# Optimization experiments

Measured on AMD Instinct MI355X. Metric: run time of the kernel, lower is better.

Reference implementation:

```python
"""Two consecutive layers of a hybrid bidirectional encoder trunk.

Layer 0 (even): pre-RMSNorm -> ONE combined input projection whose columns are split into
  (A) multi-head latent attention: low-rank q latent and kv latent (each RMS-normed), per-head
      up-projections, decoupled rotary key shared by all heads, QK-norm, dense bidirectional
  (B) grouped-query attention with per-head QK-norm and 2-D axial rotary positions over the
      token grid (row = t // GRID_W, col = t % GRID_W), dense bidirectional
  both swept in 128-query blocks; head outputs concatenated -> ONE output projection -> residual.
Layer 1 (odd): pre-RMSNorm -> (C) windowed grouped-query attention (each token sees the
  tokens within +-128 of it) with a learned per-head sink logit, QK-norm and partial rotary
  (first quarter of each head's dims), computed in banded blocks -> output projection -> residual.
Every layer: pre-RMSNorm -> dense squared-ReLU MLP (hidden 4 * D_MODEL) -> residual.
Input x: (BATCH, SEQ, D_MODEL) float32. Output: (BATCH, SEQ, D_MODEL).
"""
import jax, jax.numpy as jnp
from jax import lax

D_MODEL = 2048
BATCH = 2
SEQ = 8192
DEPTH = 2

GRID_W = 64
Q_BLOCK = 128
NORM_EPS = 1e-6
ROPE_THETA = 500000.0
AXIAL_THETA = 10000.0
MLA_HEADS = 8
MLA_Q_LORA = 512
MLA_KV_LORA = 256
MLA_NOPE_DIM = 128
MLA_ROPE_DIM = 64
MLA_QK_DIM = MLA_NOPE_DIM + MLA_ROPE_DIM
MLA_V_DIM = 128
GQA_HEADS = 8
GQA_KV_HEADS = 2
GQA_HEAD_DIM = 128
SWA_HEADS = 32
SWA_KV_HEADS = 4
SWA_HEAD_DIM = 64
SWA_WINDOW = 128
SWA_ROT_DIM = SWA_HEAD_DIM // 4
D_FF = 4 * D_MODEL
EVEN_IN = MLA_Q_LORA + MLA_KV_LORA + MLA_ROPE_DIM + (GQA_HEADS + 2 * GQA_KV_HEADS) * GQA_HEAD_DIM
EVEN_OUT = MLA_HEADS * MLA_V_DIM + GQA_HEADS * GQA_HEAD_DIM
ODD_IN = (SWA_HEADS + 2 * SWA_KV_HEADS) * SWA_HEAD_DIM
ODD_OUT = SWA_HEADS * SWA_HEAD_DIM
N_EVEN = (DEPTH + 1) // 2
N_ODD = DEPTH // 2


def rms_norm(x, gain):
    xf = x.astype(jnp.float32)
    y = xf * lax.rsqrt(jnp.mean(xf * xf, axis=-1, keepdims=True) + NORM_EPS)
    return (y * gain.astype(jnp.float32)).astype(x.dtype)


def rope_table(pos, dim, theta):
    inv = jnp.float32(theta) ** (-jnp.arange(0, dim, 2, dtype=jnp.float32) / dim)
    ang = pos.astype(jnp.float32)[:, None] * inv[None, :]
    return jnp.cos(ang), jnp.sin(ang)


def apply_rope(x, cos, sin):
    half = x.shape[-1] // 2
    c = cos[None, :, None, :].astype(x.dtype)
    s = sin[None, :, None, :].astype(x.dtype)
    x1 = x[..., :half]
    x2 = x[..., half:]
    return jnp.concatenate([x1 * c - x2 * s, x2 * c + x1 * s], axis=-1)


def dense_block_attention(q, k, v, scale):
    B, S, Hq, dk = q.shape
    Hkv = k.shape[2]
    G = Hq // Hkv
    dv = v.shape[-1]
    nb = S // Q_BLOCK
    qb = jnp.swapaxes(q.reshape(B, nb, Q_BLOCK, Hkv, G, dk), 0, 1)

    def one_block(qblk):
        s = jnp.einsum('bqhgd,bkhd->bhgqk', qblk, k, preferred_element_type=jnp.float32) * scale
        p = jax.nn.softmax(s, axis=-1).astype(v.dtype)
        return jnp.einsum('bhgqk,bkhd->bqhgd', p, v)

    o = lax.map(one_block, qb)
    return jnp.swapaxes(o, 0, 1).reshape(B, S, Hq, dv)


def banded_window_attention(q, k, v, sink, scale):
    B, S, Hq, d = q.shape
    Hkv = k.shape[2]
    G = Hq // Hkv
    nb = S // Q_BLOCK
    span = Q_BLOCK + 2 * SWA_WINDOW
    pad = ((0, 0), (SWA_WINDOW, SWA_WINDOW), (0, 0), (0, 0))
    kp = jnp.pad(k, pad)
    vp = jnp.pad(v, pad)
    qb = jnp.swapaxes(q.reshape(B, nb, Q_BLOCK, Hkv, G, d), 0, 1)
    sink_b = sink.astype(jnp.float32).reshape(1, Hkv, G, 1, 1)
    offs_q = jnp.arange(Q_BLOCK)
    offs_k = jnp.arange(span) - SWA_WINDOW

    def one_block(args):
        i, qblk = args
        start = i * Q_BLOCK
        kblk = lax.dynamic_slice_in_dim(kp, start, span, axis=1)
        vblk = lax.dynamic_slice_in_dim(vp, start, span, axis=1)
        q_pos = start + offs_q
        k_pos = start + offs_k
        valid = (jnp.abs(q_pos[:, None] - k_pos[None, :]) <= SWA_WINDOW) & ((k_pos >= 0) & (k_pos < S))[None, :]
        s = jnp.einsum('bqhgd,bkhd->bhgqk', qblk, kblk, preferred_element_type=jnp.float32) * scale
        s = jnp.where(valid, s, -jnp.inf)
        m = jnp.maximum(jnp.max(s, axis=-1, keepdims=True), sink_b)
        p = jnp.exp(s - m)
        denom = jnp.sum(p, axis=-1, keepdims=True) + jnp.exp(sink_b - m)
        p = (p / denom).astype(v.dtype)
        return jnp.einsum('bhgqk,bkhd->bqhgd', p, vblk)

    o = lax.map(one_block, (jnp.arange(nb), qb))
    return jnp.swapaxes(o, 0, 1).reshape(B, S, Hq, d)


def even_mixer(h, w_in, q_lat_norm, kv_lat_norm, w_uq, w_ukv, q_norm, k_nope_norm, k_rope_norm,
               g_q_norm, g_k_norm, w_out, mla_cos, mla_sin, row_cos, row_sin, col_cos, col_sin):
    B, S, _ = h.shape
    proj = h @ w_in
    o1 = MLA_Q_LORA
    o2 = o1 + MLA_KV_LORA
    o3 = o2 + MLA_ROPE_DIM
    o4 = o3 + GQA_HEADS * GQA_HEAD_DIM
    o5 = o4 + GQA_KV_HEADS * GQA_HEAD_DIM
    c_q = proj[..., :o1]
    c_kv = proj[..., o1:o2]
    k_rope = proj[..., o2:o3]
    q_g = proj[..., o3:o4].reshape(B, S, GQA_HEADS, GQA_HEAD_DIM)
    k_g = proj[..., o4:o5].reshape(B, S, GQA_KV_HEADS, GQA_HEAD_DIM)
    v_g = proj[..., o5:].reshape(B, S, GQA_KV_HEADS, GQA_HEAD_DIM)

    q_a = (rms_norm(c_q, q_lat_norm) @ w_uq).reshape(B, S, MLA_HEADS, MLA_QK_DIM)
    q_a = rms_norm(q_a, q_norm)
    q_a = jnp.concatenate([q_a[..., :MLA_NOPE_DIM], apply_rope(q_a[..., MLA_NOPE_DIM:], mla_cos, mla_sin)], axis=-1)
    kv = (rms_norm(c_kv, kv_lat_norm) @ w_ukv).reshape(B, S, MLA_HEADS, MLA_NOPE_DIM + MLA_V_DIM)
    k_nope = rms_norm(kv[..., :MLA_NOPE_DIM], k_nope_norm)
    v_a = kv[..., MLA_NOPE_DIM:]
    k_r = apply_rope(rms_norm(k_rope, k_rope_norm)[:, :, None, :], mla_cos, mla_sin)
    k_a = jnp.concatenate([k_nope, jnp.broadcast_to(k_r, (B, S, MLA_HEADS, MLA_ROPE_DIM))], axis=-1)
    o_a = dense_block_attention(q_a, k_a, v_a, MLA_QK_DIM ** -0.5)

    half = GQA_HEAD_DIM // 2
    def axial(t):
        return jnp.concatenate([apply_rope(t[..., :half], row_cos, row_sin), apply_rope(t[..., half:], col_cos, col_sin)], axis=-1)
    q_g = axial(rms_norm(q_g, g_q_norm))
    k_g = axial(rms_norm(k_g, g_k_norm))
    o_g = dense_block_attention(q_g, k_g, v_g, GQA_HEAD_DIM ** -0.5)

    merged = jnp.concatenate([o_a.reshape(B, S, -1), o_g.reshape(B, S, -1)], axis=-1)
    return merged @ w_out


def odd_mixer(h, w_qkv, q_norm, k_norm, sink, w_out, swa_cos, swa_sin):
    B, S, _ = h.shape
    qkv = h @ w_qkv
    nq = SWA_HEADS * SWA_HEAD_DIM
    nk = SWA_KV_HEADS * SWA_HEAD_DIM
    q = rms_norm(qkv[..., :nq].reshape(B, S, SWA_HEADS, SWA_HEAD_DIM), q_norm)
    k = rms_norm(qkv[..., nq:nq + nk].reshape(B, S, SWA_KV_HEADS, SWA_HEAD_DIM), k_norm)
    v = qkv[..., nq + nk:].reshape(B, S, SWA_KV_HEADS, SWA_HEAD_DIM)
    q = jnp.concatenate([apply_rope(q[..., :SWA_ROT_DIM], swa_cos, swa_sin), q[..., SWA_ROT_DIM:]], axis=-1)
    k = jnp.concatenate([apply_rope(k[..., :SWA_ROT_DIM], swa_cos, swa_sin), k[..., SWA_ROT_DIM:]], axis=-1)
    o = banded_window_attention(q, k, v, sink, SWA_HEAD_DIM ** -0.5)
    return o.reshape(B, S, -1) @ w_out


def squared_relu_mlp(x, gain, w_up, w_down):
    h = rms_norm(x, gain) @ w_up
    return jnp.square(jax.nn.relu(h)) @ w_down


def _dense(k, shape):
    return jax.random.normal(k, shape, jnp.float32) * (shape[-2] ** -0.5)


def _gain(k, shape):
    return 1.0 + 0.02 * jax.random.normal(k, shape, jnp.float32)


def setup_inputs(seed: int = 0) -> dict:
    key = jax.random.key(seed)
    ks = jax.random.split(key, 22)
    return {
        'x': jax.random.normal(ks[0], (BATCH, SEQ, D_MODEL), jnp.float32),
        'even_norm': _gain(ks[1], (N_EVEN, D_MODEL)),
        'even_w_in': _dense(ks[2], (N_EVEN, D_MODEL, EVEN_IN)),
        'mla_q_lat_norm': _gain(ks[3], (N_EVEN, MLA_Q_LORA)),
        'mla_kv_lat_norm': _gain(ks[4], (N_EVEN, MLA_KV_LORA)),
        'mla_w_uq': _dense(ks[5], (N_EVEN, MLA_Q_LORA, MLA_HEADS * MLA_QK_DIM)),
        'mla_w_ukv': _dense(ks[6], (N_EVEN, MLA_KV_LORA, MLA_HEADS * (MLA_NOPE_DIM + MLA_V_DIM))),
        'mla_q_norm': _gain(ks[7], (N_EVEN, MLA_QK_DIM)),
        'mla_k_nope_norm': _gain(ks[8], (N_EVEN, MLA_NOPE_DIM)),
        'mla_k_rope_norm': _gain(ks[9], (N_EVEN, MLA_ROPE_DIM)),
        'gqa_q_norm': _gain(ks[10], (N_EVEN, GQA_HEAD_DIM)),
        'gqa_k_norm': _gain(ks[11], (N_EVEN, GQA_HEAD_DIM)),
        'even_w_out': _dense(ks[12], (N_EVEN, EVEN_OUT, D_MODEL)),
        'odd_norm': _gain(ks[13], (N_ODD, D_MODEL)),
        'odd_w_qkv': _dense(ks[14], (N_ODD, D_MODEL, ODD_IN)),
        'swa_q_norm': _gain(ks[15], (N_ODD, SWA_HEAD_DIM)),
        'swa_k_norm': _gain(ks[16], (N_ODD, SWA_HEAD_DIM)),
        'swa_sink': jax.random.normal(ks[17], (N_ODD, SWA_HEADS), jnp.float32),
        'odd_w_out': _dense(ks[18], (N_ODD, ODD_OUT, D_MODEL)),
        'mlp_norm': _gain(ks[19], (DEPTH, D_MODEL)),
        'mlp_w_up': _dense(ks[20], (DEPTH, D_MODEL, D_FF)),
        'mlp_w_down': _dense(ks[21], (DEPTH, D_FF, D_MODEL)),
    }


def reference(x, even_norm, even_w_in, mla_q_lat_norm, mla_kv_lat_norm, mla_w_uq, mla_w_ukv,
              mla_q_norm, mla_k_nope_norm, mla_k_rope_norm, gqa_q_norm, gqa_k_norm, even_w_out,
              odd_norm, odd_w_qkv, swa_q_norm, swa_k_norm, swa_sink, odd_w_out,
              mlp_norm, mlp_w_up, mlp_w_down):
    B, S, _ = x.shape
    rows = S // GRID_W
    pos = jnp.arange(S)
    row_pos = jnp.repeat(jnp.arange(rows), GRID_W)
    col_pos = jnp.tile(jnp.arange(GRID_W), rows)
    mla_cos, mla_sin = rope_table(pos, MLA_ROPE_DIM, ROPE_THETA)
    row_cos, row_sin = rope_table(row_pos, GQA_HEAD_DIM // 2, AXIAL_THETA)
    col_cos, col_sin = rope_table(col_pos, GQA_HEAD_DIM // 2, AXIAL_THETA)
    swa_cos, swa_sin = rope_table(pos, SWA_ROT_DIM, ROPE_THETA)
    for layer in range(DEPTH):
        i = layer // 2
        if layer % 2 == 0:
            x = x + even_mixer(rms_norm(x, even_norm[i]), even_w_in[i], mla_q_lat_norm[i], mla_kv_lat_norm[i],
                               mla_w_uq[i], mla_w_ukv[i], mla_q_norm[i], mla_k_nope_norm[i], mla_k_rope_norm[i],
                               gqa_q_norm[i], gqa_k_norm[i], even_w_out[i],
                               mla_cos, mla_sin, row_cos, row_sin, col_cos, col_sin)
        else:
            x = x + odd_mixer(rms_norm(x, odd_norm[i]), odd_w_qkv[i], swa_q_norm[i], swa_k_norm[i],
                              swa_sink[i], odd_w_out[i], swa_cos, swa_sin)
        x = x + squared_relu_mlp(x, mlp_norm[layer], mlp_w_up[layer], mlp_w_down[layer])
    return x
```

## Files before the change

### kernel.hip

```cpp
#include <hip/hip_runtime.h>
#include <hip/hip_cooperative_groups.h>
#include <cstdio>
#include <cstdint>
#include <cmath>
#include <cstring>
namespace cg = cooperative_groups;

namespace pg8 {
#define PG8_LAS __attribute__((address_space(3)))
typedef unsigned short bf16_t;
typedef short bf16x8 __attribute__((ext_vector_type(8)));
typedef float f32x4 __attribute__((ext_vector_type(4)));
typedef unsigned u32x4 __attribute__((ext_vector_type(4)));
constexpr int BM = 256, BK = 64, HALF = 128, HTB = HALF * BK * 2  , STAGE_BYTES = 8 * HTB, NXCD = 8, WGM = 8;

__host__ __device__ __forceinline__ int lds_byte(int r, int c) { const int st = (r >> 4) * 2 + (c >> 5), rr = r & 15, cc = c & 31, ob = rr * 64 + cc * 2; return st * 1024 + (ob ^ (((ob >> 9) & 1) << 5)); }
__host__ __device__ __forceinline__ void stage_rc(int b, int& R, int& C) { const int st = b / 1024, sb = b % 1024, swz = sb ^ (((sb >> 9) & 1) << 5); R = (st >> 1) * 16 + swz / 64; C = (st & 1) * 32 + (swz % 64) / 2; }
__host__ __device__ __forceinline__ int perm32(int rho) { const int n = rho >> 4, i = rho & 15; return 8 * (i >> 2) + 4 * n + (i & 3); }

struct Unit { int pm, pn; };
struct Gemm { const bf16_t* A; const bf16_t* Bt; int M, N, K; };

struct StaticOrder {
    int nM, nN, nwg, G, c;
    __host__ __device__ void init(int M, int N, int G_, int c_) { nM = M / BM; nN = N / BM; nwg = nM * nN; G = G_; c = c_; }
    __host__ __device__ bool next(int i, Unit& u) const {
        const long L = (long)i * G + c; if (L >= nwg) return false;
        int wgid = (int)L; { const int q = nwg / NXCD, r = nwg % NXCD, xcd = wgid % NXCD, off = wgid / NXCD; wgid = (xcd < r ? xcd * (q + 1) : r * (q + 1) + (xcd - r) * q) + off; }
        const int nig = WGM * nN, gid = wgid / nig, fm = gid * WGM, gsz = (nM - fm) < WGM ? (nM - fm) : WGM;
        u.pm = fm + ((wgid % nig) % gsz); u.pn = (wgid % nig) / gsz; return true;
    }
    __device__ __forceinline__ void a_ready(const Unit&) const {}
    __device__ __forceinline__ void done(const Unit&) const {}
};

__device__ __forceinline__ unsigned cvt_pk_bf16(float lo, float hi) { unsigned r; asm volatile("v_cvt_pk_bf16_f32 %0, %1, %2" : "=v"(r) : "v"(lo), "v"(hi)); return r; }
typedef float f32x2 __attribute__((ext_vector_type(2)));
__device__ __forceinline__ f32x2 gelu_pk(f32x2 v) {
    const f32x2 av = __builtin_elementwise_abs(v), d = av * 0.2316418882f + 1.0f;
    f32x2 t; t.x = __builtin_amdgcn_rcpf(d.x); t.y = __builtin_amdgcn_rcpf(d.y);
    f32x2 q = t * 0.5307027145f + (-0.7265760135f); q = q * t + 0.7107068705f; q = q * t + (-0.142248368f); q = q * t + 0.127414796f; q = q * t;
    const f32x2 s = (v * v) * (-0.72134752044f);
    f32x2 e; e.x = __builtin_amdgcn_exp2f(s.x); e.y = __builtin_amdgcn_exp2f(s.y);
    const f32x2 m = v * (q * e), r = v - m;
    f32x2 o; o.x = v.x < 0.f ? m.x : r.x; o.y = v.y < 0.f ? m.y : r.y; return o;
}

template <int ACT  > struct EpiBf16 {
    static constexpr bool PERM = true, AFTER_DRAIN = false; static_assert(ACT == 0 || ACT == 1, "EpiBf16: ACT is 0 (none) or 1 (gelu_pk)");
    bf16_t* O; int ldc; const float* bias; int split_cols; size_t split_stride; float scale0;
    __device__ __forceinline__ void operator()(const f32x4 (&acc)[2][2][4][2], const Unit& u, int wr, int wc, int fr, int fq) const {
        const int row0 = u.pm * BM + wr * 64 + fr; int colt = u.pn * BM; bf16_t* base = O;
        float sc = 1.f; if (split_cols) { const int t = colt / split_cols; base += (size_t)t * split_stride; colt -= t * split_cols; if (t == 0) sc = scale0; }
        const int col0 = colt + wc * 32 + 8 * fq, bcol0 = u.pn * BM + wc * 32 + 8 * fq;
        f32x4 bv[2][2];
#pragma unroll
        for (int bj = 0; bj < 2; ++bj)
#pragma unroll
            for (int n = 0; n < 2; ++n) bv[bj][n] = bias ? *(const f32x4*)(bias + bcol0 + bj * HALF + 4 * n) : (f32x4){0.f, 0.f, 0.f, 0.f};
#pragma unroll
        for (int ai = 0; ai < 2; ++ai)
#pragma unroll
            for (int m = 0; m < 4; ++m) { bf16_t* rowp = base + (size_t)(row0 + ai * HALF + m * 16) * ldc + col0;
#pragma unroll
                for (int bj = 0; bj < 2; ++bj) { f32x4 v0 = acc[ai][bj][m][0] + bv[bj][0], v1 = acc[ai][bj][m][1] + bv[bj][1];
                    if (ACT == 1) { f32x2 a = gelu_pk((f32x2){v0[0], v0[1]}), b = gelu_pk((f32x2){v0[2], v0[3]}), c = gelu_pk((f32x2){v1[0], v1[1]}), d = gelu_pk((f32x2){v1[2], v1[3]});
                        v0 = (f32x4){a.x, a.y, b.x, b.y}; v1 = (f32x4){c.x, c.y, d.x, d.y}; }
                    v0 = v0 * sc; v1 = v1 * sc; u32x4 w; w.x = cvt_pk_bf16(v0[0], v0[1]); w.y = cvt_pk_bf16(v0[2], v0[3]); w.z = cvt_pk_bf16(v1[0], v1[1]); w.w = cvt_pk_bf16(v1[2], v1[3]);
                    *(u32x4*)(rowp + bj * HALF) = w; } }
    }
};

template <int ACT  > struct EpiB {
    static constexpr bool PERM = true, AFTER_DRAIN = false;
    bf16_t* O; int ldc;
    __device__ __forceinline__ void operator()(const f32x4 (&acc)[2][2][4][2], const Unit& u, int wr, int wc, int fr, int fq) const {
        const int row0 = u.pm * BM + wr * 64 + fr; const int col0 = u.pn * BM + wc * 32 + 8 * fq;
#pragma unroll
        for (int ai = 0; ai < 2; ++ai)
#pragma unroll
            for (int m = 0; m < 4; ++m) { bf16_t* rowp = O + (size_t)(row0 + ai * HALF + m * 16) * ldc + col0;
#pragma unroll
                for (int bj = 0; bj < 2; ++bj) { f32x4 v0 = acc[ai][bj][m][0], v1 = acc[ai][bj][m][1];
                    if (ACT == 2) {
#pragma unroll
                        for (int e = 0; e < 4; ++e) { float a = fmaxf(v0[e], 0.f), b = fmaxf(v1[e], 0.f); v0[e] = a * a; v1[e] = b * b; } }
                    u32x4 w; w.x = cvt_pk_bf16(v0[0], v0[1]); w.y = cvt_pk_bf16(v0[2], v0[3]); w.z = cvt_pk_bf16(v1[0], v1[1]); w.w = cvt_pk_bf16(v1[2], v1[3]);
                    *(u32x4*)(rowp + bj * HALF) = w; } }
    }
};
struct EpiRes {
    static constexpr bool PERM = true, AFTER_DRAIN = false;
    const float* base; float* out; int ldc;
    __device__ __forceinline__ void operator()(const f32x4 (&acc)[2][2][4][2], const Unit& u, int wr, int wc, int fr, int fq) const {
        const int row0 = u.pm * BM + wr * 64 + fr; const int col0 = u.pn * BM + wc * 32 + 8 * fq;
#pragma unroll
        for (int ai = 0; ai < 2; ++ai)
#pragma unroll
            for (int m = 0; m < 4; ++m) { const size_t off = (size_t)(row0 + ai * HALF + m * 16) * ldc + col0;
#pragma unroll
                for (int bj = 0; bj < 2; ++bj)
#pragma unroll
                    for (int n = 0; n < 2; ++n) { const f32x4 b = *(const f32x4*)(base + off + bj * HALF + 4 * n); *(f32x4*)(out + off + bj * HALF + 4 * n) = b + acc[ai][bj][m][n]; } }
    }
};

template <class Epi, class Sched, bool ALIGN_EPI = false, bool SP2 = false>
__device__ __forceinline__ void gemm_phase(PG8_LAS unsigned char* lds, const Gemm g, const Sched& S, const Epi& E) {
    const int tid = threadIdx.x, wid = __builtin_amdgcn_readfirstlane(tid >> 6), lane = tid & 63, wr = wid >> 2, wc = wid & 3, fr = lane & 15, fq = lane >> 4;
    const int K = g.K, nt = K / BK;
    unsigned voffA[2], voffB[2];
#pragma unroll
    for (int i = 0; i < 2; ++i) { int R, C; stage_rc(tid * 16 + i * 8192, R, C); const int Rb = Epi::PERM ? ((R & ~31) + perm32(R & 31)) : R;
        voffA[i] = (unsigned)(R * K + C) * 2u; voffB[i] = (unsigned)(Rb * K + C) * 2u; }
    const size_t kstep = (size_t)(BK * 2);
    const size_t hstep = (size_t)HALF * K * 2;
    const size_t tstep = 2 * hstep;
    const unsigned ldsw = (unsigned)wid * 1024u;
    const int aoff = lds_byte(wr * 64 + fr, fq * 8), boff = lds_byte(wc * 32 + fr, fq * 8);
#define PG8_SA(b, h) (((b) * 2 + (h)) * HTB)
#define PG8_SB(b, h) ((4 + (b) * 2 + (h)) * HTB)
#define PG8_STAGE(bufoff, gbase, voff) do { _Pragma("unroll") for (int _i = 0; _i < 2; ++_i) \
        __builtin_amdgcn_global_load_lds((const unsigned*)((const char*)(gbase) + (voff)[_i]), (PG8_LAS unsigned*)(lds + (bufoff) + ldsw + _i * 8192), 16, 0, 0); } while (0)
#define PG8_LDA(dst, b, h) do { _Pragma("unroll") for (int m = 0; m < 4; ++m) _Pragma("unroll") for (int k = 0; k < 2; ++k) dst[m][k] = *(const PG8_LAS bf16x8*)(lds + PG8_SA(b, h) + aoff + m * 2048 + k * 1024); } while (0)
#define PG8_LDB(dst, b, h) do { _Pragma("unroll") for (int n = 0; n < 2; ++n) _Pragma("unroll") for (int k = 0; k < 2; ++k) dst[n][k] = *(const PG8_LAS bf16x8*)(lds + PG8_SB(b, h) + boff + n * 2048 + k * 1024); } while (0)
#define PG8_MMA(ai, bj, At, Bt) do { __builtin_amdgcn_s_setprio(1); _Pragma("unroll") for (int m = 0; m < 4; ++m) _Pragma("unroll") for (int n = 0; n < 2; ++n) _Pragma("unroll") for (int k = 0; k < 2; ++k) \
        acc[ai][bj][m][n] = __builtin_amdgcn_mfma_f32_16x16x32_bf16(Bt[n][k], At[m][k], acc[ai][bj][m][n], 0, 0, 0); __builtin_amdgcn_s_setprio(0); } while (0)
#define PG8_WAIT_V(n) asm volatile("s_waitcnt vmcnt(" #n ")" ::: "memory")
#define PG8_WAIT_L(n) asm volatile("s_waitcnt lgkmcnt(" #n ")" ::: "memory")
#define PG8_BAR __builtin_amdgcn_s_barrier()
#define PG8_SCHED __builtin_amdgcn_sched_barrier(0)
    Unit cur, nxt; int ui = 0;
    if (!S.next(0, cur)) return;
    f32x4 acc[2][2][4][2];
#pragma unroll
    for (int a = 0; a < 2; ++a)
#pragma unroll
        for (int b = 0; b < 2; ++b)
#pragma unroll
            for (int m = 0; m < 4; ++m)
#pragma unroll
                for (int n = 0; n < 2; ++n) acc[a][b][m][n] = (f32x4){0.f, 0.f, 0.f, 0.f};
    bf16x8 At[4][2], B0[2][2], B1[2][2];
    const char* cA = (const char*)g.A + (size_t)cur.pm * tstep; const char* cB = (const char*)g.Bt + (size_t)cur.pn * tstep;
    S.a_ready(cur);
    if constexpr (SP2) {
        PG8_STAGE(PG8_SB(0, 0), cB, voffB); PG8_STAGE(PG8_SB(0, 1), cB + hstep, voffB); PG8_STAGE(PG8_SA(0, 0), cA, voffA); PG8_STAGE(PG8_SA(0, 1), cA + hstep, voffA);
        if (wr == 1) PG8_BAR;
        PG8_WAIT_V(2); PG8_BAR;
        PG8_STAGE(PG8_SB(1, 0), cB + kstep, voffB); PG8_STAGE(PG8_SA(1, 0), cA + kstep, voffA); PG8_STAGE(PG8_SB(1, 1), cB + hstep + kstep, voffB);
        PG8_WAIT_V(6); PG8_BAR;
    } else {
        PG8_STAGE(PG8_SB(0, 0), cB, voffB); PG8_STAGE(PG8_SA(0, 0), cA, voffA); PG8_STAGE(PG8_SB(0, 1), cB + hstep, voffB); PG8_STAGE(PG8_SA(0, 1), cA + hstep, voffA);
        if (wr == 1) PG8_BAR;
        PG8_WAIT_V(4); PG8_BAR;
        PG8_STAGE(PG8_SB(1, 0), cB + kstep, voffB); PG8_STAGE(PG8_SA(1, 0), cA + kstep, voffA); PG8_STAGE(PG8_SB(1, 1), cB + hstep + kstep, voffB);
        PG8_WAIT_V(6); PG8_BAR;
    }
    for (;;) {
        const bool has_next = S.next(ui + 1, nxt);
        const char* nA = has_next ? (const char*)g.A + (size_t)nxt.pm * tstep : cA; const char* nB = has_next ? (const char*)g.Bt + (size_t)nxt.pn * tstep : cB;
        for (int t = 0; t < nt; t += 2) {
            const bool last = (t == nt - 2);
            const char* a1 = cA + (size_t)(t + 1) * kstep;
            const char* a2 = last ? nA : cA + (size_t)(t + 2) * kstep; const char* b2 = last ? nB : cB + (size_t)(t + 2) * kstep;
            const char* a3 = a2 + kstep; const char* b3 = b2 + kstep;
            if (last && has_next) S.a_ready(nxt);
            if constexpr (SP2) {
            PG8_LDB(B0, 0, 0); PG8_LDB(B1, 0, 1); PG8_SCHED; PG8_LDA(At, 0, 0); PG8_STAGE(PG8_SA(1, 1), a1 + hstep, voffA);
            PG8_WAIT_V(8); PG8_WAIT_L(0); PG8_BAR; PG8_MMA(0, 0, At, B0); PG8_MMA(0, 1, At, B1); PG8_BAR; PG8_SCHED;
            PG8_LDA(At, 0, 1); PG8_STAGE(PG8_SB(0, 0), b2, voffB); PG8_STAGE(PG8_SB(0, 1), b2 + hstep, voffB); PG8_STAGE(PG8_SA(0, 0), a2, voffA);
            PG8_WAIT_V(8); PG8_WAIT_L(0); PG8_BAR; PG8_MMA(1, 0, At, B0); PG8_MMA(1, 1, At, B1); PG8_BAR; PG8_SCHED;
            PG8_LDB(B0, 1, 0); PG8_LDB(B1, 1, 1); PG8_SCHED; PG8_LDA(At, 1, 0); PG8_STAGE(PG8_SA(0, 1), a2 + hstep, voffA);
            PG8_WAIT_V(8); PG8_WAIT_L(0); PG8_BAR; PG8_MMA(0, 0, At, B0); PG8_MMA(0, 1, At, B1); PG8_BAR; PG8_SCHED;
            PG8_LDA(At, 1, 1); PG8_STAGE(PG8_SB(1, 0), b3, voffB); PG8_STAGE(PG8_SB(1, 1), b3 + hstep, voffB); PG8_STAGE(PG8_SA(1, 0), a3, voffA);
            PG8_WAIT_V(8); PG8_WAIT_L(0); PG8_BAR; PG8_MMA(1, 0, At, B0); PG8_MMA(1, 1, At, B1); PG8_BAR; PG8_SCHED;
            } else {
            PG8_LDB(B0, 0, 0); PG8_SCHED; PG8_LDA(At, 0, 0); PG8_STAGE(PG8_SA(1, 1), a1 + hstep, voffA);
            PG8_WAIT_L(8); PG8_BAR; PG8_WAIT_L(0); PG8_MMA(0, 0, At, B0); PG8_BAR; PG8_SCHED;
            PG8_LDB(B1, 0, 1); PG8_STAGE(PG8_SB(0, 0), b2, voffB);
            PG8_BAR; PG8_WAIT_L(0); PG8_MMA(0, 1, At, B1); PG8_BAR;
            PG8_LDA(At, 0, 1); PG8_STAGE(PG8_SA(0, 0), a2, voffA);
            PG8_BAR; PG8_WAIT_L(0); PG8_MMA(1, 0, At, B0); PG8_BAR; PG8_SCHED;
            PG8_STAGE(PG8_SB(0, 1), b2 + hstep, voffB);
            PG8_WAIT_V(6); PG8_BAR; PG8_MMA(1, 1, At, B1); PG8_BAR;
            PG8_LDB(B0, 1, 0); PG8_SCHED; PG8_LDA(At, 1, 0); PG8_STAGE(PG8_SA(0, 1), a2 + hstep, voffA);
            PG8_WAIT_L(8); PG8_BAR; PG8_WAIT_L(0); PG8_MMA(0, 0, At, B0); PG8_BAR; PG8_SCHED;
            PG8_LDB(B1, 1, 1); PG8_STAGE(PG8_SB(1, 0), b3, voffB);
            PG8_BAR; PG8_WAIT_L(0); PG8_MMA(0, 1, At, B1); PG8_BAR;
            PG8_LDA(At, 1, 1); PG8_STAGE(PG8_SA(1, 0), a3, voffA);
            PG8_BAR; PG8_WAIT_L(0); PG8_MMA(1, 0, At, B0); PG8_BAR; PG8_SCHED;
            PG8_STAGE(PG8_SB(1, 1), b3 + hstep, voffB);
            PG8_WAIT_V(6); PG8_BAR; PG8_MMA(1, 1, At, B1); PG8_BAR;
            }
        }
        if constexpr (ALIGN_EPI) { if (wr == 0) PG8_BAR; }
        if constexpr (!Epi::AFTER_DRAIN) { E(acc, cur, wr, wc, fr, fq); S.done(cur); }
        if (!has_next) break;
#pragma unroll
        for (int a = 0; a < 2; ++a)
#pragma unroll
            for (int b = 0; b < 2; ++b)
#pragma unroll
                for (int m = 0; m < 4; ++m)
#pragma unroll
                    for (int n = 0; n < 2; ++n) acc[a][b][m][n] = (f32x4){0.f, 0.f, 0.f, 0.f};
        cur = nxt; cA = nA; cB = nB; ++ui;
        if constexpr (ALIGN_EPI) { if (wr == 1) PG8_BAR; }
    }
    PG8_WAIT_V(0);
    if constexpr (!ALIGN_EPI) { if (wr == 0) PG8_BAR; }
    PG8_BAR;
    if constexpr (Epi::AFTER_DRAIN) { E.fused(acc, cur, wr, wc, fr, fq, lds, wid, lane); S.done(cur); }
#undef PG8_SA
#undef PG8_SB
#undef PG8_STAGE
#undef PG8_LDA
#undef PG8_LDB
#undef PG8_MMA
#undef PG8_WAIT_V
#undef PG8_WAIT_L
#undef PG8_BAR
#undef PG8_SCHED
}
}

namespace att {
typedef unsigned short bf16;
using bf16x8 = __attribute__((ext_vector_type(8))) short;
using s16x4  = __attribute__((ext_vector_type(4))) short;
using f32x16 = __attribute__((ext_vector_type(16))) float;
using u32x4  = __attribute__((ext_vector_type(4))) unsigned;
constexpr int NW = 8, QBLK = 32, KVBLK = 64;
#define SBAR() __builtin_amdgcn_sched_barrier(0)
__device__ __forceinline__ int crow(int r, int hi) { return (r & 3) + 8 * (r >> 2) + 4 * hi; }
__device__ __forceinline__ unsigned cvtpk(float lo, float hi) { unsigned r; asm volatile("v_cvt_pk_bf16_f32 %0, %1, %2" : "=v"(r) : "v"(lo), "v"(hi)); return r; }
template <int DK> __device__ __forceinline__ int kswz(int row, int colB) { return row * (DK * 2) + (colB ^ ((row & 7) << 4)); }

__device__ __forceinline__ void partialSM(f32x16& p0, f32x16& p1, float& m_reg, float& mn, float& alpha, const float C, const float thr_raw) {
  float pmax = p0[0];
#pragma unroll
  for (int r = 1; r < 16; ++r) pmax = fmaxf(pmax, p0[r]);
#pragma unroll
  for (int r = 0; r < 16; ++r) pmax = fmaxf(pmax, p1[r]);
  { auto rr = __builtin_amdgcn_permlane32_swap(__float_as_uint(pmax), __float_as_uint(pmax), false, false);
    pmax = fmaxf(__uint_as_float(rr[0]), __uint_as_float(rr[1])); }
  if (__builtin_expect(__all(pmax - m_reg <= thr_raw), 1)) { mn = m_reg; alpha = 1.f; }
  else { mn = fmaxf(m_reg, pmax); alpha = __builtin_amdgcn_exp2f((m_reg - mn) * C); m_reg = mn; }
  float mnC = -mn * C;
#pragma unroll
  for (int r = 0; r < 16; ++r) p0[r] = fmaf(p0[r], C, mnC);
#pragma unroll
  for (int r = 0; r < 16; ++r) p1[r] = fmaf(p1[r], C, mnC);
#pragma unroll
  for (int r = 0; r < 16; ++r) p0[r] = __builtin_amdgcn_exp2f(p0[r]);
}
__device__ __forceinline__ void finishSM(f32x16& p0, f32x16& p1, float alpha, float& l_reg, bf16x8& pa0, bf16x8& pa1, bf16x8& pa2, bf16x8& pa3) {
#pragma unroll
  for (int r = 0; r < 16; ++r) p1[r] = __builtin_amdgcn_exp2f(p1[r]);
  float ps = 0;
#pragma unroll
  for (int r = 0; r < 16; ++r) ps += p0[r];
#pragma unroll
  for (int r = 0; r < 16; ++r) ps += p1[r];
  { auto rr = __builtin_amdgcn_permlane32_swap(__float_as_uint(ps), __float_as_uint(ps), false, false);
    ps = __uint_as_float(rr[0]) + __uint_as_float(rr[1]); }
  l_reg = l_reg * alpha + ps;
#define PK4(P, BASE, OUT) do { unsigned a0 = cvtpk(P[BASE + 0], P[BASE + 1]), a1 = cvtpk(P[BASE + 2], P[BASE + 3]);   \
    unsigned b0 = cvtpk(P[BASE + 4], P[BASE + 5]), b1 = cvtpk(P[BASE + 6], P[BASE + 7]);                              \
    auto r0 = __builtin_amdgcn_permlane32_swap(a0, b0, false, false); auto r1 = __builtin_amdgcn_permlane32_swap(a1, b1, false, false); \
    u32x4 w = {r0[0], r1[0], r0[1], r1[1]}; OUT = *reinterpret_cast<bf16x8*>(&w); } while (0)
  PK4(p0, 0, pa0); PK4(p0, 8, pa1); PK4(p1, 0, pa2); PK4(p1, 8, pa3);
#undef PK4
}
template <int DK> __device__ __forceinline__ void qkt(f32x16& p0, f32x16& p1, const char* Ks, const int (&kb)[4], const bf16x8* qr) {
  p0 = f32x16{}; p1 = f32x16{};
#pragma unroll
  for (int d0 = 0; d0 < DK / 16; ++d0) { const int e = d0 & 3, g = d0 >> 2;
    bf16x8 b0 = *reinterpret_cast<const bf16x8*>(Ks + kb[e] + g * 128);
    bf16x8 b1 = *reinterpret_cast<const bf16x8*>(Ks + kb[e] + g * 128 + 32 * DK * 2);
    p0 = __builtin_amdgcn_mfma_f32_32x32x16_bf16(b0, qr[d0], p0, 0, 0, 0);
    p1 = __builtin_amdgcn_mfma_f32_32x32x16_bf16(b1, qr[d0], p1, 0, 0, 0);
    if (DK > 128 && (d0 & 3) == 3) SBAR(); }
}
template <int NCB> __device__ __forceinline__ int v_st(int k, int c) { const int kk = (k & ~0xC) | ((k & 4) << 1) | ((k & 8) >> 1); return ((kk >> 3) * NCB + (c >> 5)) * 512 + ((kk & 7) * 32 + (c & 31)) * 2; }
__device__ __forceinline__ int v_rd_base(int lane) { return ((lane & 3) << 3) | (((lane >> 2) & 3) << 6) | (((lane >> 4) & 1) << 5) | (((lane >> 5) & 1) << 8); }
template <int OFF> __device__ __forceinline__ s16x4 tr_read(int vb) {
  s16x4 r; asm volatile("ds_read_b64_tr_b16 %0, %1 offset:%2" : "=&v"(r) : "v"(vb), "i"(OFF) : "memory"); return r;
}
template <int D0, int NCB> __device__ __forceinline__ void pv_one(f32x16& od, int vb, bf16x8 pa0, bf16x8 pa1, bf16x8 pa2, bf16x8 pa3) {
#define VOFF(ks, half) (D0 * 512 + (ks) * (1024 * NCB) + (half) * (512 * NCB))
  const s16x4 l0 = tr_read<VOFF(0, 0)>(vb), h0 = tr_read<VOFF(0, 1)>(vb), l1 = tr_read<VOFF(1, 0)>(vb), h1 = tr_read<VOFF(1, 1)>(vb);
  const s16x4 l2 = tr_read<VOFF(2, 0)>(vb), h2 = tr_read<VOFF(2, 1)>(vb), l3 = tr_read<VOFF(3, 0)>(vb), h3 = tr_read<VOFF(3, 1)>(vb);
#undef VOFF
  asm volatile("s_waitcnt lgkmcnt(0)" ::: "memory"); SBAR();
#define PK(L, H) (bf16x8){L[0], L[1], L[2], L[3], H[0], H[1], H[2], H[3]}
  od = __builtin_amdgcn_mfma_f32_32x32x16_bf16(pa0, PK(l0, h0), od, 0, 0, 0);
  od = __builtin_amdgcn_mfma_f32_32x32x16_bf16(pa1, PK(l1, h1), od, 0, 0, 0);
  od = __builtin_amdgcn_mfma_f32_32x32x16_bf16(pa2, PK(l2, h2), od, 0, 0, 0);
  od = __builtin_amdgcn_mfma_f32_32x32x16_bf16(pa3, PK(l3, h3), od, 0, 0, 0);
#undef PK
}
template <int NCB> __device__ __forceinline__ void pv_all(f32x16* o, int vb, bf16x8 pa0, bf16x8 pa1, bf16x8 pa2, bf16x8 pa3) {
  pv_one<0, NCB>(o[0], vb, pa0, pa1, pa2, pa3); pv_one<1, NCB>(o[1], vb, pa0, pa1, pa2, pa3);
  if constexpr (NCB == 4) { pv_one<2, NCB>(o[2], vb, pa0, pa1, pa2, pa3); pv_one<3, NCB>(o[3], vb, pa0, pa1, pa2, pa3); }
}

template <int DK, int DV, bool SWA, bool TWO>
__device__ __forceinline__ void attn_unit(const bf16* __restrict__ Qrow, const bf16* __restrict__ Kh, const bf16* __restrict__ Vh, bf16* __restrict__ Ow, const int ldo,
                                          const int kstart, const int NT, const int qpos, const int seq, const int win,
                                          const float m_init, const float l_init, const float C, const float thr_raw, char* lds) {
  constexpr int NCB = DV / 32, SHM_V = KVBLK * DV * 2, SHM_K = KVBLK * DK * 2, KCH = DK / 8, VCH = DV / 8, NKC = DK / 64, NVC = DV / 64;
  int tid = threadIdx.x; asm volatile("" : "+v"(tid));
  const int wid = tid >> 6, lane = tid & 63, r32 = lane & 31, hi = lane >> 5;
  char* V_lds = lds; char* K_lds = lds + 2 * SHM_V;
  float* ws = (float*)(lds + 2 * SHM_V + 2 * SHM_K) + wid * 64; float* li_l = ws; float* al_l = ws + 32;
  float m_reg = m_init, l_reg = l_init; f32x16 o[NCB]; bf16x8 qr[DK / 16];
#pragma unroll
  for (int d = 0; d < NCB; ++d) o[d] = f32x16{};
#pragma unroll
  for (int d0 = 0; d0 < DK / 16; ++d0) qr[d0] = *reinterpret_cast<const bf16x8*>(Qrow + d0 * 16 + hi * 8);
  unsigned koff[NKC], voff[NVC]; int kdst[NKC], vdst[NVC], krow0 = 0;
#pragma unroll
  for (int i = 0; i < NKC; ++i) { const int c = tid + 512 * i, row = c / KCH, col = (c % KCH) * 8; koff[i] = (unsigned)(row * DK + col) * 2u; kdst[i] = kswz<DK>(row, col * 2); if (i == 0) krow0 = row; }
#pragma unroll
  for (int i = 0; i < NVC; ++i) { const int c = tid + 512 * i, row = c / VCH, col = (c % VCH) * 8; voff[i] = (unsigned)(row * DV + col) * 2u; vdst[i] = v_st<NCB>(row, col); }
  const int vb0 = (int)(uintptr_t)V_lds + v_rd_base(lane);
  int kb[4];
#pragma unroll
  for (int e = 0; e < 4; ++e) kb[e] = kswz<DK>(r32, (e * 16 + hi * 8) * 2);
  bf16x8 ks[NKC], vs[NVC];
#define SLOAD(k0) do { if constexpr (SWA) { static_assert(!SWA || (NKC == 1 && NVC == 1 && DK == DV), "SWA path: one chunk per thread"); \
      const int kr_ = min(max((k0) + krow0, 0), seq - 1) - krow0; const char* Kt = (const char*)Kh + (long)kr_ * (DK * 2); const char* Vt = (const char*)Vh + (long)kr_ * (DV * 2); \
      vs[0] = *reinterpret_cast<const bf16x8*>(Vt + voff[0]); ks[0] = *reinterpret_cast<const bf16x8*>(Kt + koff[0]); } \
    else { const char* Kt = (const char*)Kh + (long)(k0) * (DK * 2); const char* Vt = (const char*)Vh + (long)(k0) * (DV * 2); \
      _Pragma("unroll") for (int i = 0; i < NVC; ++i) vs[i] = *reinterpret_cast<const bf16x8*>(Vt + voff[i]); \
      _Pragma("unroll") for (int i = 0; i < NKC; ++i) ks[i] = *reinterpret_cast<const bf16x8*>(Kt + koff[i]); } } while (0)
#define SWRITE(b) do { _Pragma("unroll") for (int i = 0; i < NVC; ++i) *(bf16x8*)(V_lds + (b) * SHM_V + vdst[i]) = vs[i]; \
    _Pragma("unroll") for (int i = 0; i < NKC; ++i) *(bf16x8*)(K_lds + (b) * SHM_K + kdst[i]) = ks[i]; } while (0)
#define SWAIT() asm volatile("s_waitcnt vmcnt(0)" ::: "memory")
#define RESC(a) do { if (__any((a) < 1.f)) { if (hi == 0) al_l[r32] = (a); asm volatile("s_waitcnt lgkmcnt(0)" ::: "memory"); \
    _Pragma("unroll") for (int d = 0; d < NCB; ++d) _Pragma("unroll") for (int r = 0; r < 16; ++r) o[d][r] *= al_l[crow(r, hi)]; } } while (0)
#define MASK(P0, P1, k0) do { if constexpr (SWA) { const int kb = (k0) + 4 * hi; \
    _Pragma("unroll") for (int r = 0; r < 16; ++r) { const int kv = kb + (r & 3) + 8 * (r >> 2); const int dq = qpos - kv; \
      if (!(dq <= win && dq >= -win && kv >= 0 && kv < seq)) P0[r] = -INFINITY; \
      const int kv2 = kv + 32, dq2 = qpos - kv2; if (!(dq2 <= win && dq2 >= -win && kv2 >= 0 && kv2 < seq)) P1[r] = -INFINITY; } } } while (0)
  f32x16 pA0, pA1, pB0, pB1; float mnA, mnB, alA, alB; bf16x8 pa0, pa1, pa2, pa3;
  if constexpr (TWO) {
  SLOAD(kstart); SWAIT(); SWRITE(0); __syncthreads();
  qkt<DK>(pA0, pA1, K_lds, kb, qr); MASK(pA0, pA1, kstart); partialSM(pA0, pA1, m_reg, mnA, alA, C, thr_raw);
  SLOAD(kstart + KVBLK);
  SWAIT(); SWRITE(1); __syncthreads();
  for (int j = 1; j + 1 < NT; j += 2) {
    SBAR(); qkt<DK>(pB0, pB1, K_lds + SHM_K, kb, qr);
    finishSM(pA0, pA1, alA, l_reg, pa0, pa1, pa2, pa3); SBAR();
    SLOAD(kstart + (j + 1) * KVBLK); SBAR();
    pv_all<NCB>(o, vb0, pa0, pa1, pa2, pa3); MASK(pB0, pB1, kstart + j * KVBLK); partialSM(pB0, pB1, m_reg, mnB, alB, C, thr_raw);
    __syncthreads(); SWAIT(); SWRITE(0);
    RESC(alB); __syncthreads();
    SBAR(); qkt<DK>(pA0, pA1, K_lds, kb, qr);
    finishSM(pB0, pB1, alB, l_reg, pa0, pa1, pa2, pa3); SBAR();
    SLOAD(kstart + (j + 2) * KVBLK); SBAR();
    pv_all<NCB>(o, vb0 + SHM_V, pa0, pa1, pa2, pa3); MASK(pA0, pA1, kstart + (j + 1) * KVBLK); partialSM(pA0, pA1, m_reg, mnA, alA, C, thr_raw);
    __syncthreads(); SWAIT(); SWRITE(1);
    RESC(alA); __syncthreads();
  }
  SBAR(); qkt<DK>(pB0, pB1, K_lds + SHM_K, kb, qr);
  finishSM(pA0, pA1, alA, l_reg, pa0, pa1, pa2, pa3); SBAR();
  pv_all<NCB>(o, vb0, pa0, pa1, pa2, pa3); MASK(pB0, pB1, kstart + (NT - 1) * KVBLK); partialSM(pB0, pB1, m_reg, mnB, alB, C, thr_raw);
  RESC(alB);
  finishSM(pB0, pB1, alB, l_reg, pa0, pa1, pa2, pa3); SBAR();
  pv_all<NCB>(o, vb0 + SHM_V, pa0, pa1, pa2, pa3);
  } else {
    SLOAD(kstart); SWAIT(); SWRITE(0); __syncthreads();
    for (int j = 0; j < NT; ++j) {
      const int bsel = j & 1;
      if (j + 1 < NT) SLOAD(kstart + (j + 1) * KVBLK);
      SBAR(); qkt<DK>(pA0, pA1, K_lds + bsel * SHM_K, kb, qr); MASK(pA0, pA1, kstart + j * KVBLK); partialSM(pA0, pA1, m_reg, mnA, alA, C, thr_raw);
      RESC(alA);
      finishSM(pA0, pA1, alA, l_reg, pa0, pa1, pa2, pa3); SBAR();
      pv_all<NCB>(o, vb0 + bsel * SHM_V, pa0, pa1, pa2, pa3);
      if (j + 1 < NT) { SWAIT(); SWRITE(bsel ^ 1); }
      __syncthreads();
    }
  }
  if (hi == 0) li_l[r32] = l_reg; asm volatile("s_waitcnt lgkmcnt(0)" ::: "memory");
  float rli[16];
#pragma unroll
  for (int r = 0; r < 16; ++r) rli[r] = __builtin_amdgcn_rcpf(li_l[crow(r, hi)]);
  __syncthreads();
  { bf16* stg = (bf16*)lds + wid * (QBLK * DV);
#pragma unroll
    for (int r = 0; r < 16; ++r) { const int orow = crow(r, hi);
#pragma unroll
      for (int d0 = 0; d0 < NCB; ++d0) stg[orow * DV + d0 * 32 + r32] = (bf16)(cvtpk(o[d0][r] * rli[r], 0.f) & 0xffffu); }
    asm volatile("s_waitcnt lgkmcnt(0)" ::: "memory");
#pragma unroll
    for (int i = 0; i < (QBLK * VCH) / 64; ++i) { const int idx = i * 64 + lane, row = idx / VCH, ch = idx % VCH;
      const u32x4 v = *(const u32x4*)(stg + row * DV + ch * 8); *(u32x4*)(Ow + (long)row * ldo + ch * 8) = v; } }
  __syncthreads();
#undef SLOAD
#undef SWRITE
#undef SWAIT
#undef RESC
#undef MASK
}
#undef SBAR
}

#define LAS __attribute__((address_space(3)))
typedef unsigned short bf16;
typedef unsigned v4u __attribute__((ext_vector_type(4)));
typedef unsigned v2u __attribute__((ext_vector_type(2)));
typedef float f32x4 __attribute__((ext_vector_type(4)));
typedef float f32x2 __attribute__((ext_vector_type(2)));
constexpr int NWAVES = 8;
constexpr int BATCH = 2, SEQ = 8192, T = BATCH * SEQ, DM = 2048, DFF = 8192;
constexpr int EVEN_IN = 2368, EVEN_IN_P = 2560, ODD_IN = 2560;
constexpr float EPS = 1e-6f;
constexpr size_t MiB = 1u << 20;
constexpr size_t WS_WIN = 1 * MiB, WS_WUQ = 11 * MiB, WS_WUKV = 13 * MiB, WS_WOE = 14 * MiB, WS_WUP = 22 * MiB, WS_WDN = 54 * MiB;
constexpr size_t WS_WQKV = 1 * MiB, WS_WOO = 14 * MiB;
constexpr size_t WS_TMLA = 86 * MiB, WS_TAX = 88 * MiB, WS_TSWA = 92 * MiB;
constexpr size_t WS_XN = 93 * MiB;
constexpr size_t WS_MRG = WS_XN;
constexpr size_t AB = 157 * MiB;
constexpr size_t WS_U = AB;
constexpr size_t WS_PROJ = AB, WS_KVR = AB, WS_QAR = AB + 80 * MiB, WS_CQN = AB + 128 * MiB, WS_CKVN = AB + 144 * MiB, WS_KR = AB + 152 * MiB, WS_QG = AB + 154 * MiB,
                 WS_KG = AB + 186 * MiB, WS_VG = AB + 194 * MiB, WS_QA = AB + 202 * MiB, WS_KA = AB + 250 * MiB, WS_VA = AB + 298 * MiB;
constexpr size_t WS_SQ = AB + 80 * MiB, WS_SK = AB + 144 * MiB, WS_SV = AB + 152 * MiB;
constexpr size_t WS_END = AB + 330 * MiB;
static_assert(WS_END <= 512 * MiB && WS_U + 256 * MiB <= 512 * MiB, "workspace map");
#ifdef PROBE_NOLDS
constexpr int LDS_BYTES = 0;
#else
constexpr int LDS_BYTES = 131072 + 1024;
#endif

__device__ __forceinline__ unsigned cvtpk2(float lo, float hi) { unsigned r; asm volatile("v_cvt_pk_bf16_f32 %0, %1, %2" : "=v"(r) : "v"(lo), "v"(hi)); return r; }
__device__ __forceinline__ float bflo(unsigned w) { return __uint_as_float(w << 16); }
__device__ __forceinline__ float bfhi(unsigned w) { return __uint_as_float(w & 0xffff0000u); }
__device__ __forceinline__ void ld8(const bf16* p, float (&v)[8]) { const v4u w = *(const v4u*)p; v[0] = bflo(w.x); v[1] = bfhi(w.x); v[2] = bflo(w.y); v[3] = bfhi(w.y); v[4] = bflo(w.z); v[5] = bfhi(w.z); v[6] = bflo(w.w); v[7] = bfhi(w.w); }
__device__ __forceinline__ void st8(bf16* p, const float (&v)[8]) { v4u w; w.x = cvtpk2(v[0], v[1]); w.y = cvtpk2(v[2], v[3]); w.z = cvtpk2(v[4], v[5]); w.w = cvtpk2(v[6], v[7]); *(v4u*)p = w; }
__device__ __forceinline__ void ld4(const bf16* p, float (&v)[4]) { const v2u w = *(const v2u*)p; v[0] = bflo(w.x); v[1] = bfhi(w.x); v[2] = bflo(w.y); v[3] = bfhi(w.y); }
__device__ __forceinline__ void st4(bf16* p, const float (&v)[4]) { v2u w; w.x = cvtpk2(v[0], v[1]); w.y = cvtpk2(v[2], v[3]); *(v2u*)p = w; }
template <int W> __device__ __forceinline__ float grp_sum(float v) {
#pragma unroll
  for (int o = 1; o < W; o <<= 1) v += __shfl_xor(v, o);
  return v;
}
__device__ __forceinline__ float sumsq8(const float (&v)[8]) { float s = 0.f;
#pragma unroll
  for (int j = 0; j < 8; ++j) s += v[j] * v[j];
  return s; }

#define XB_TMO      128
#define XB_XCNT(j)  (256  + 64 * (j))
#define XB_XSUB(j)  (1280 + 64 * (j))
#define XB_XGEN(j)  (2304 + 64 * (j))
#define XB_TOP      3328
#define XB_TOPGEN   3392
#define XCD_BAR_WORDS 3456
#define XB_SPIN_CAP (1u << 18)

__device__ __forceinline__ unsigned xb_ld(unsigned* p)              { return __hip_atomic_load(p, __ATOMIC_RELAXED, __HIP_MEMORY_SCOPE_AGENT); }
__device__ __forceinline__ unsigned xb_add(unsigned* p, unsigned v) { return __hip_atomic_fetch_add(p, v, __ATOMIC_RELAXED, __HIP_MEMORY_SCOPE_AGENT); }
__device__ __forceinline__ unsigned xb_xcc_id() { return (unsigned)__builtin_amdgcn_s_getreg((3 << 11) | 20) & 0xFu; }
#define XB_SPIN(cond, bar) do { unsigned _sp = 0; while (cond) { __builtin_amdgcn_s_sleep(1); \
    if ((++_sp & 255u) == 0u) { if (xb_ld(&(bar)[XB_TMO])) break; if (_sp > XB_SPIN_CAP) { atomicAdd(&(bar)[XB_TMO], 1u); break; } } } } while (0)

struct XcdBarrier {
    unsigned* bar; unsigned x;
    volatile LAS unsigned* st;
};

__device__ __forceinline__ XcdBarrier xcd_barrier_post(unsigned* bar, volatile LAS unsigned* st) {
    XcdBarrier b; b.bar = bar; b.x = xb_xcc_id(); b.st = st;
    if (threadIdx.x == 0) (void)xb_add(&bar[XB_XCNT(b.x)], 1u);
    return b;
}
__device__ __forceinline__ void xcd_barrier_complete(unsigned* bar, unsigned x, unsigned& nloc, unsigned& nx) {
    const unsigned G = gridDim.x * gridDim.y * gridDim.z;
    unsigned sum, cnt, mine, sp = 0u;
    for (;;) {
        sum = 0u; cnt = 0u; mine = 0u;
#pragma unroll
        for (unsigned j = 0; j < 16; ++j) { const unsigned c = xb_ld(&bar[XB_XCNT(j)]); sum += c; cnt += (c > 0u) ? 1u : 0u; mine = (j == x) ? c : mine; }
        if (sum == G) break;
        __builtin_amdgcn_s_sleep(1);
        if ((++sp & 255u) == 0u) { if (xb_ld(&bar[XB_TMO])) break; if (sp > XB_SPIN_CAP) { atomicAdd(&bar[XB_TMO], 1u); break; } }
    }
    nloc = mine > 0u ? mine : 1u; nx = cnt > 0u ? cnt : 1u;
}

__device__ __forceinline__ void xcd_barrier(const XcdBarrier& b) {
    asm volatile("s_waitcnt vmcnt(0)" ::: "memory");
    __syncthreads();
    if (threadIdx.x == 0) {
        unsigned* bar = b.bar;
        __builtin_amdgcn_s_waitcnt(0);
        unsigned nloc = b.st[0], nx = b.st[1];
        if (nloc == 0u) { xcd_barrier_complete(bar, b.x, nloc, nx); b.st[0] = nloc; b.st[1] = nx; }
        const unsigned old = xb_add(&bar[XB_XSUB(b.x)], 1u);
        const unsigned gen = old / nloc;
        if (old + 1u == (gen + 1u) * nloc) {
            __builtin_amdgcn_fence(__ATOMIC_RELEASE, "agent");
            asm volatile("s_waitcnt vmcnt(0)" ::: "memory");
            const unsigned og = xb_add(&bar[XB_TOP], 1u);
            const unsigned tg = og / nx;
            if (og + 1u == (tg + 1u) * nx) xb_add(&bar[XB_TOPGEN], 1u);
            else XB_SPIN(xb_ld(&bar[XB_TOPGEN]) == tg, bar);
            __builtin_amdgcn_fence(__ATOMIC_ACQUIRE, "agent");
            xb_add(&bar[XB_XGEN(b.x)], 1u);
            asm volatile("s_waitcnt vmcnt(0)" ::: "memory");
        } else {
            XB_SPIN(xb_ld(&bar[XB_XGEN(b.x)]) == gen, bar);
            __builtin_amdgcn_fence(__ATOMIC_ACQUIRE, "agent");
            asm volatile("s_waitcnt vmcnt(0)" ::: "memory");
        }
    }
    __syncthreads();
}

struct Args {
  const float* in[22]; float* out; unsigned char* ws;
  float inv_mla[32], inv_ax[32], inv_swa[8];
};

struct Ctx { int lane, wave, gw, NGW, G, vcu; unsigned char* ws; };

__device__ __forceinline__ void transpose_item(const float* W, int K, int N, bf16* WT, LAS float* scr, int item, int lane) {
  const int nblk = N / 32, kb = item / nblk, nb = item % nblk, k0 = 64 * kb, n0 = 32 * nb;
#pragma unroll 8
  for (int i = 0; i < 32; ++i) { const int kk = 2 * i + (lane >> 5); scr[kk * 33 + (lane & 31)] = W[(size_t)(k0 + kk) * N + n0 + (lane & 31)]; }
  asm volatile("s_waitcnt lgkmcnt(0)" ::: "memory");
  const int c = lane & 7;
#pragma unroll
  for (int j = 0; j < 4; ++j) { const int n = (lane >> 3) + 8 * j; const LAS float* s = scr + (8 * c) * 33 + n;
    v4u o; o.x = cvtpk2(s[0 * 33], s[1 * 33]); o.y = cvtpk2(s[2 * 33], s[3 * 33]); o.z = cvtpk2(s[4 * 33], s[5 * 33]); o.w = cvtpk2(s[6 * 33], s[7 * 33]);
    *(v4u*)(WT + (size_t)(n0 + n) * K + k0 + 8 * c) = o; }
  asm volatile("s_waitcnt lgkmcnt(0)" ::: "memory");
}
__device__ __forceinline__ void rms_row(const float* xrow, const float* gain, bf16* orow, int lane) {
  f32x4 v[8]; float s = 0.f;
#pragma unroll
  for (int j = 0; j < 8; ++j) { v[j] = *((const f32x4*)xrow + lane + 64 * j); s += (v[j].x * v[j].x + v[j].y * v[j].y) + (v[j].z * v[j].z + v[j].w * v[j].w); }
  const float rstd = 1.0f / sqrtf(grp_sum<64>(s) * (1.f / DM) + EPS);
#pragma unroll
  for (int j = 0; j < 8; ++j) { const f32x4 g = *((const f32x4*)gain + lane + 64 * j); v2u w; w.x = cvtpk2(v[j].x * rstd * g.x, v[j].y * rstd * g.y); w.y = cvtpk2(v[j].z * rstd * g.z, v[j].w * rstd * g.w);
    *((v2u*)orow + lane + 64 * j) = w; }
}
__device__ __forceinline__ void norm_phase(const Ctx& c, const float* x, const float* gain, bf16* xn) {
  for (int m = c.gw; m < T; m += c.NGW) rms_row(x + (size_t)m * DM, gain, xn + (size_t)m * DM, c.lane);
}
__device__ __forceinline__ f32x2 sincos_rev(float ang) {
  double fr = (double)ang * 0.15915494309189533577; fr -= rint(fr); const float f = (float)fr;
  return (f32x2){__builtin_amdgcn_cosf(f), __builtin_amdgcn_sinf(f)};
}

__device__ __forceinline__ void prologue(const Ctx& c, const Args& a, LAS unsigned char* lds) {
  LAS float* scr = (LAS float*)(lds + c.wave * 16384);
  unsigned char* ws = c.ws;
  int base = 0;
#define DO_W(inidx, K_, N_, off, srcoff) do { const int items = ((K_) / 64) * ((N_) / 32); const float* W = a.in[inidx] + (srcoff); bf16* WT = (bf16*)(ws + (off)); \
    const int first = (c.gw - (base % c.NGW) + c.NGW) % c.NGW; \
    for (int it = first; it < items; it += c.NGW) transpose_item(W, (K_), (N_), WT, scr, it, c.lane); \
    base += items; } while (0)
  DO_W(2, DM, EVEN_IN, WS_WIN, 0); DO_W(5, 512, 1536, WS_WUQ, 0); DO_W(6, 256, 2048, WS_WUKV, 0); DO_W(12, DM, DM, WS_WOE, 0);
  DO_W(20, DM, DFF, WS_WUP, 0); DO_W(21, DFF, DM, WS_WDN, 0);
#undef DO_W
  { v4u* z = (v4u*)((bf16*)(ws + WS_WIN) + (size_t)EVEN_IN * DM); const int n16 = (EVEN_IN_P - EVEN_IN) * DM / 8;
    for (int i = c.gw * 64 + c.lane; i < n16; i += c.NGW * 64) z[i] = (v4u){0u, 0u, 0u, 0u}; }
  { f32x2* tm = (f32x2*)(ws + WS_TMLA); f32x2* ta = (f32x2*)(ws + WS_TAX); f32x2* tsw = (f32x2*)(ws + WS_TSWA);
    const int gt = c.gw * 64 + c.lane, NT_ = c.NGW * 64;
    for (int i = gt; i < SEQ * 32; i += NT_) { const int s = i >> 5, f = i & 31; tm[i] = sincos_rev((float)s * a.inv_mla[f]); }
    for (int i = gt; i < SEQ * 64; i += NT_) { const int s = i >> 6, f = i & 63; const int pos = (f < 32) ? (s >> 6) : (s & 63); ta[i] = sincos_rev((float)pos * a.inv_ax[f & 31]); }
    for (int i = gt; i < SEQ * 8; i += NT_) { const int s = i >> 3, f = i & 7; tsw[i] = sincos_rev((float)s * a.inv_swa[f]); } }
  norm_phase(c, a.in[0], a.in[1], (bf16*)(ws + WS_XN));
}

__device__ __forceinline__ void convert_layer1(const Ctx& c, const Args& a, LAS unsigned char* lds) {
  LAS float* scr = (LAS float*)(lds + c.wave * 16384);
  unsigned char* ws = c.ws;
  int base = 0;
#define DO_W(inidx, K_, N_, off, srcoff) do { const int items = ((K_) / 64) * ((N_) / 32); const float* W = a.in[inidx] + (srcoff); bf16* WT = (bf16*)(ws + (off)); \
    const int first = (c.gw - (base % c.NGW) + c.NGW) % c.NGW; \
    for (int it = first; it < items; it += c.NGW) transpose_item(W, (K_), (N_), WT, scr, it, c.lane); \
    base += items; } while (0)
  DO_W(14, DM, ODD_IN, WS_WQKV, 0); DO_W(18, DM, DM, WS_WOO, 0); DO_W(20, DM, DFF, WS_WUP, (size_t)DM * DFF); DO_W(21, DFF, DM, WS_WDN, (size_t)DM * DFF);
#undef DO_W
}
__device__ __forceinline__ void post_proj(const Ctx& c, const Args& a) {
  unsigned char* ws = c.ws; const int l = c.lane;
  const bf16* PROJ = (const bf16*)(ws + WS_PROJ);
  bf16* CQN = (bf16*)(ws + WS_CQN); bf16* CKVN = (bf16*)(ws + WS_CKVN); bf16* KR = (bf16*)(ws + WS_KR);
  bf16* QG = (bf16*)(ws + WS_QG); bf16* KG = (bf16*)(ws + WS_KG); bf16* VG = (bf16*)(ws + WS_VG);
  const f32x2* tm = (const f32x2*)(ws + WS_TMLA); const f32x2* ta = (const f32x2*)(ws + WS_TAX);
  const float* g_qlat = a.in[3]; const float* g_kvlat = a.in[4]; const float* g_krope = a.in[9]; const float* g_gq = a.in[10]; const float* g_gk = a.in[11];
  for (int t = c.gw; t < T; t += c.NGW) {
    const int b = t / SEQ, s = t % SEQ; const bf16* pr = PROJ + (size_t)t * EVEN_IN_P;
    float v[8], o[8];
    { ld8(pr + 8 * l, v); const float rstd = 1.0f / sqrtf(grp_sum<64>(sumsq8(v)) * (1.f / 512) + EPS);
#pragma unroll
      for (int j = 0; j < 8; ++j) o[j] = v[j] * rstd * g_qlat[8 * l + j];
      st8(CQN + (size_t)t * 512 + 8 * l, o); }
    { const bool act = l < 40; if (act) ld8(pr + 512 + 8 * l, v); else {
#pragma unroll
        for (int j = 0; j < 8; ++j) v[j] = 0.f; }
      float ss = grp_sum<8>(sumsq8(v)); const float ss8 = ss; ss += __shfl_xor(ss, 8); ss += __shfl_xor(ss, 16);
      if (l < 32) { const float rstd = 1.0f / sqrtf(ss * (1.f / 256) + EPS);
#pragma unroll
        for (int j = 0; j < 8; ++j) o[j] = v[j] * rstd * g_kvlat[8 * l + j];
        st8(CKVN + (size_t)t * 256 + 8 * l, o); }
      const int lr = l & 7; const float rstd8 = 1.0f / sqrtf(ss8 * (1.f / 64) + EPS); float nv[8], pv_[8];
#pragma unroll
      for (int j = 0; j < 8; ++j) nv[j] = v[j] * rstd8 * g_krope[(8 * lr + j) & 63];
#pragma unroll
      for (int j = 0; j < 8; ++j) pv_[j] = __shfl_xor(nv[j], 4);
      if (l >= 32 && l < 40) {
#pragma unroll
        for (int j = 0; j < 8; ++j) { const f32x2 cs = tm[s * 32 + 8 * (lr & 3) + j]; o[j] = (lr & 4) ? (nv[j] * cs.x + pv_[j] * cs.y) : (nv[j] * cs.x - pv_[j] * cs.y); }
        st8(KR + (size_t)t * 64 + 8 * lr, o); } }
#pragma unroll
    for (int pass = 0; pass < 3; ++pass) {
      const int hl = l >> 4, ll = l & 15;
      ld8(pr + 832 + pass * 512 + 8 * l, v);
      const float rstd = 1.0f / sqrtf(grp_sum<16>(sumsq8(v)) * (1.f / 128) + EPS);
      const float* g = (pass < 2) ? g_gq : g_gk; float nv[8], pv_[8];
#pragma unroll
      for (int j = 0; j < 8; ++j) nv[j] = v[j] * rstd * g[8 * ll + j];
#pragma unroll
      for (int j = 0; j < 8; ++j) pv_[j] = __shfl_xor(nv[j], 4);
#pragma unroll
      for (int j = 0; j < 8; ++j) { const f32x2 cs = ta[s * 64 + ((ll & 8) ? 32 : 0) + 8 * (ll & 3) + j]; o[j] = (ll & 4) ? (nv[j] * cs.x + pv_[j] * cs.y) : (nv[j] * cs.x - pv_[j] * cs.y); }
      if (pass < 2) st8(QG + ((size_t)(b * 8 + pass * 4 + hl) * SEQ + s) * 128 + 8 * ll, o);
      else if (hl < 2) st8(KG + ((size_t)(b * 2 + hl) * SEQ + s) * 128 + 8 * ll, o);
      else st8(VG + ((size_t)(b * 2 + (hl - 2)) * SEQ + s) * 128 + 8 * ll, v);
    }
  }
}
__device__ __forceinline__ void post_mla(const Ctx& c, const Args& a) {
  unsigned char* ws = c.ws; const int l = c.lane, hl = l >> 4, ll = l & 15;
  const bf16* QAR = (const bf16*)(ws + WS_QAR); const bf16* KVR = (const bf16*)(ws + WS_KVR); const bf16* KR = (const bf16*)(ws + WS_KR);
  bf16* QA = (bf16*)(ws + WS_QA); bf16* KA = (bf16*)(ws + WS_KA); bf16* VA = (bf16*)(ws + WS_VA);
  const f32x2* tm = (const f32x2*)(ws + WS_TMLA);
  const float* g_q = a.in[7]; const float* g_kn = a.in[8];
  for (int t = c.gw; t < T; t += c.NGW) {
    const int b = t / SEQ, s = t % SEQ;
#pragma unroll
    for (int pass = 0; pass < 2; ++pass) {
      const int h = pass * 4 + hl;
      {
        const bf16* q = QAR + (size_t)t * 1536 + h * 192; float v[8], r[4], o[8], ro[4];
        ld8(q + 8 * ll, v); ld4(q + 128 + 4 * ll, r);
        float ss = sumsq8(v) + (r[0] * r[0] + r[1] * r[1]) + (r[2] * r[2] + r[3] * r[3]);
        const float rstd = 1.0f / sqrtf(grp_sum<16>(ss) * (1.f / 192) + EPS);
#pragma unroll
        for (int j = 0; j < 8; ++j) o[j] = v[j] * rstd * g_q[8 * ll + j];
        float nr[4], pr_[4];
#pragma unroll
        for (int j = 0; j < 4; ++j) nr[j] = r[j] * rstd * g_q[128 + 4 * ll + j];
#pragma unroll
        for (int j = 0; j < 4; ++j) pr_[j] = __shfl_xor(nr[j], 8);
#pragma unroll
        for (int j = 0; j < 4; ++j) { const f32x2 cs = tm[s * 32 + 4 * (ll & 7) + j]; ro[j] = (ll & 8) ? (nr[j] * cs.x + pr_[j] * cs.y) : (nr[j] * cs.x - pr_[j] * cs.y); }
        bf16* qo = QA + ((size_t)(b * 8 + h) * SEQ + s) * 192; st8(qo + 8 * ll, o); st4(qo + 128 + 4 * ll, ro); }
      {
        const bf16* kv = KVR + (size_t)t * 2048 + h * 256; float v[8], o[8];
        ld8(kv + 8 * ll, v);
        const float rstd = 1.0f / sqrtf(grp_sum<16>(sumsq8(v)) * (1.f / 128) + EPS);
#pragma unroll
        for (int j = 0; j < 8; ++j) o[j] = v[j] * rstd * g_kn[8 * ll + j];
        bf16* ko = KA + ((size_t)(b * 8 + h) * SEQ + s) * 192; st8(ko + 8 * ll, o);
        *(v2u*)(ko + 128 + 4 * ll) = *(const v2u*)(KR + (size_t)t * 64 + 4 * ll);
        *(v4u*)(VA + ((size_t)(b * 8 + h) * SEQ + s) * 128 + 8 * ll) = *(const v4u*)(kv + 128 + 8 * ll); }
    }
  }
}
__device__ __forceinline__ void post_qkv(const Ctx& c, const Args& a) {
  unsigned char* ws = c.ws; const int l = c.lane, hl = l >> 3, ll = l & 7;
  const bf16* QKV = (const bf16*)(ws + WS_PROJ);
  bf16* SQ = (bf16*)(ws + WS_SQ); bf16* SK = (bf16*)(ws + WS_SK); bf16* SV = (bf16*)(ws + WS_SV);
  const f32x2* tsw = (const f32x2*)(ws + WS_TSWA);
  const float* g_q = a.in[15]; const float* g_k = a.in[16];
  for (int t = c.gw; t < T; t += c.NGW) {
    const int b = t / SEQ, s = t % SEQ; const bf16* pr = QKV + (size_t)t * ODD_IN;
#pragma unroll
    for (int pass = 0; pass < 5; ++pass) {
      float v[8], o[8], nv[8], pv_[8];
      ld8(pr + pass * 512 + 8 * l, v);
      const float rstd = 1.0f / sqrtf(grp_sum<8>(sumsq8(v)) * (1.f / 64) + EPS);
      const float* g = (pass < 4) ? g_q : g_k;
#pragma unroll
      for (int j = 0; j < 8; ++j) nv[j] = v[j] * rstd * g[8 * ll + j];
#pragma unroll
      for (int j = 0; j < 8; ++j) pv_[j] = __shfl_xor(nv[j], 1);
#pragma unroll
      for (int j = 0; j < 8; ++j) { const f32x2 cs = tsw[s * 8 + j]; o[j] = (ll >= 2) ? nv[j] : ((ll & 1) ? (nv[j] * cs.x + pv_[j] * cs.y) : (nv[j] * cs.x - pv_[j] * cs.y)); }
      if (pass < 4) st8(SQ + ((size_t)(b * 32 + pass * 8 + hl) * SEQ + s) * 64 + 8 * ll, o);
      else if (hl < 4) st8(SK + ((size_t)(b * 4 + hl) * SEQ + s) * 64 + 8 * ll, o);
      else st8(SV + ((size_t)(b * 4 + (hl - 4)) * SEQ + s) * 64 + 8 * ll, v);
    }
  }
}

#ifdef NO_GEMM
#define GEMM_PHASE(EPI_T, epi, Aoff, Boff, N_, K_) do { (void)(epi); } while (0)
#else
#define GEMM_PHASE(EPI_T, epi, Aoff, Boff, N_, K_) do { \
    pg8::Gemm g_{(const pg8::bf16_t*)(ws + (Aoff)), (const pg8::bf16_t*)(ws + (Boff)), T, (N_), (K_)}; pg8::StaticOrder S_; S_.init(T, (N_), c.G, (int)blockIdx.x); \
    pg8::gemm_phase<EPI_T, pg8::StaticOrder, true, true>(ldsl, g_, S_, (epi)); } while (0)
#endif

__global__ void __launch_bounds__(NWAVES * 64, 2) fwd_megakernel(Args a) {
  extern __shared__ __attribute__((aligned(16))) unsigned char lds[];
#ifdef NO_SYNC
  struct { __device__ void sync() const { __syncthreads(); } } grid;
#else
  cg::grid_group grid = cg::this_grid();
#endif
  LAS unsigned char* ldsl = (LAS unsigned char*)lds;
#define MKCTX() do { int t_ = threadIdx.x; asm volatile("" : "+v"(t_)); c.lane = t_ & 63; c.wave = __builtin_amdgcn_readfirstlane(t_ >> 6); c.G = gridDim.x; \
    { const int bx = blockIdx.x; c.vcu = (c.G % 8 == 0) ? (bx % 8) * (c.G / 8) + bx / 8 : bx; } \
    c.gw = blockIdx.x * NWAVES + c.wave; c.NGW = c.G * NWAVES; c.ws = a.ws; } while (0)
  Ctx c; MKCTX();
  volatile LAS unsigned* bst = (volatile LAS unsigned*)(ldsl + 131072 + 512);
  if (threadIdx.x < 2) bst[threadIdx.x] = 0u;
  __syncthreads();
  XcdBarrier xbar = xcd_barrier_post((unsigned*)a.ws, bst);
#ifdef USE_CG_ALL
#define SEAM() do { grid.sync(); MKCTX(); } while (0)
#else
#define SEAM() do { xcd_barrier(xbar); MKCTX(); } while (0)
#endif
  unsigned char* ws = a.ws;
  float* X = a.out;

#ifndef NO_PRO
  prologue(c, a, ldsl);
#endif
  grid.sync(); MKCTX();
  { pg8::EpiB<0> E{(pg8::bf16_t*)(ws + WS_PROJ), EVEN_IN_P}; GEMM_PHASE(pg8::EpiB<0>, E, WS_XN, WS_WIN, EVEN_IN_P, DM); }
  SEAM();
#ifndef NO_POST
  post_proj(c, a);
#endif
  SEAM();
  { pg8::EpiB<0> E{(pg8::bf16_t*)(ws + WS_QAR), 1536}; GEMM_PHASE(pg8::EpiB<0>, E, WS_CQN, WS_WUQ, 1536, 512); }
  { pg8::EpiB<0> E{(pg8::bf16_t*)(ws + WS_KVR), 2048}; GEMM_PHASE(pg8::EpiB<0>, E, WS_CKVN, WS_WUKV, 2048, 256); }
  SEAM();
#ifndef NO_POST
  post_mla(c, a);
#endif
  SEAM();
  {
    constexpr float L2E = 1.4426950408889634f;
    const int nper = (512 + c.G - 1) / c.G;
    for (int i = 0; i < nper; ++i) {
      const int u = c.vcu * nper + i; if (u >= 512) break;
      int tid = threadIdx.x; asm volatile("" : "+v"(tid)); const int wid = tid >> 6, lane = tid & 63, r32 = lane & 31;
      const int bh = u >> 5, qb = u & 31, b = bh >> 3, h = bh & 7;
      const float sc = 0.07216878364870322f;
      const att::bf16* Q = (const att::bf16*)(ws + WS_QA) + ((size_t)bh * SEQ + qb * 256 + wid * 32 + r32) * 192;
      const att::bf16* K = (const att::bf16*)(ws + WS_KA) + (size_t)bh * SEQ * 192;
      const att::bf16* V = (const att::bf16*)(ws + WS_VA) + (size_t)bh * SEQ * 128;
      att::bf16* O = (att::bf16*)(ws + WS_MRG) + ((size_t)b * SEQ + qb * 256 + wid * 32) * 2048 + h * 128;
#ifndef NO_A192
      att::attn_unit<192, 128, false, false>(Q, K, V, O, 2048, 0, SEQ / 64, 0, SEQ, 0, -1e30f, 0.f, sc * L2E, 8.f / sc, (char*)lds);
#endif
    }
    for (int i = 0; i < nper; ++i) {
      const int u = c.vcu * nper + i; if (u >= 512) break;
      int tid = threadIdx.x; asm volatile("" : "+v"(tid)); const int wid = tid >> 6, lane = tid & 63, r32 = lane & 31;
      const int bh = u >> 5, qb = u & 31, b = bh >> 3, h = bh & 7, kvh = h >> 2;
      const float sc = 0.08838834764831845f;
      const att::bf16* Q = (const att::bf16*)(ws + WS_QG) + ((size_t)bh * SEQ + qb * 256 + wid * 32 + r32) * 128;
      const att::bf16* K = (const att::bf16*)(ws + WS_KG) + (size_t)(b * 2 + kvh) * SEQ * 128;
      const att::bf16* V = (const att::bf16*)(ws + WS_VG) + (size_t)(b * 2 + kvh) * SEQ * 128;
      att::bf16* O = (att::bf16*)(ws + WS_MRG) + ((size_t)b * SEQ + qb * 256 + wid * 32) * 2048 + 1024 + h * 128;
#ifndef NO_A128
      att::attn_unit<128, 128, false, true>(Q, K, V, O, 2048, 0, SEQ / 64, 0, SEQ, 0, -1e30f, 0.f, sc * L2E, 8.f / sc, (char*)lds);
#endif
    }
  }
  SEAM();
  { pg8::EpiRes E{a.in[0], X, DM}; GEMM_PHASE(pg8::EpiRes, E, WS_MRG, WS_WOE, DM, DM); }
  SEAM();
#ifndef NO_POST
  norm_phase(c, X, a.in[19], (bf16*)(ws + WS_XN));
#endif
  SEAM();
  { pg8::EpiB<2> E{(pg8::bf16_t*)(ws + WS_U), DFF}; GEMM_PHASE(pg8::EpiB<2>, E, WS_XN, WS_WUP, DFF, DM); }
  SEAM();
  { pg8::EpiRes E{X, X, DM}; GEMM_PHASE(pg8::EpiRes, E, WS_U, WS_WDN, DM, DFF); }
  SEAM();
#ifndef NO_PRO
  convert_layer1(c, a, ldsl);
#endif
#ifndef NO_POST
  norm_phase(c, X, a.in[13], (bf16*)(ws + WS_XN));
#endif
  SEAM();
  { pg8::EpiB<0> E{(pg8::bf16_t*)(ws + WS_PROJ), ODD_IN}; GEMM_PHASE(pg8::EpiB<0>, E, WS_XN, WS_WQKV, ODD_IN, DM); }
  SEAM();
#ifndef NO_POST
  post_qkv(c, a);
#endif
  SEAM();
  {
    constexpr float L2E = 1.4426950408889634f; const float sc = 0.125f;
    const int nper = (2048 + c.G - 1) / c.G;
    for (int i = 0; i < nper; ++i) {
      const int u = c.vcu * nper + i; if (u >= 2048) break;
      int tid = threadIdx.x; asm volatile("" : "+v"(tid)); const int wid = tid >> 6, lane = tid & 63, r32 = lane & 31;
      const int b = u >> 10, kvh = (u >> 8) & 3, rb = u & 255, h = kvh * 8 + wid;
      const att::bf16* Q = (const att::bf16*)(ws + WS_SQ) + ((size_t)(b * 32 + h) * SEQ + rb * 32 + r32) * 64;
      const att::bf16* K = (const att::bf16*)(ws + WS_SK) + (size_t)(b * 4 + kvh) * SEQ * 64;
      const att::bf16* V = (const att::bf16*)(ws + WS_SV) + (size_t)(b * 4 + kvh) * SEQ * 64;
      att::bf16* O = (att::bf16*)(ws + WS_MRG) + ((size_t)b * SEQ + rb * 32) * 2048 + h * 64;
      const float sink = a.in[17][h];
#ifndef NO_A64
      att::attn_unit<64, 64, true, true>(Q, K, V, O, 2048, rb * 32 - 128, 6, rb * 32 + r32, SEQ, 128, sink / sc, 1.f, sc * L2E, 8.f / sc, (char*)lds);
#endif
    }
  }
  SEAM();
  { pg8::EpiRes E{X, X, DM}; GEMM_PHASE(pg8::EpiRes, E, WS_MRG, WS_WOO, DM, DM); }
  SEAM();
#ifndef NO_POST
  norm_phase(c, X, a.in[19] + DM, (bf16*)(ws + WS_XN));
#endif
  SEAM();
  { pg8::EpiB<2> E{(pg8::bf16_t*)(ws + WS_U), DFF}; GEMM_PHASE(pg8::EpiB<2>, E, WS_XN, WS_WUP, DFF, DM); }
  SEAM();
  { pg8::EpiRes E{X, X, DM}; GEMM_PHASE(pg8::EpiRes, E, WS_U, WS_WDN, DM, DFF); }
}

extern "C" void kernel_launch(void* const* d_in, const int* in_sizes, int n_in, void* d_out, int out_size, void* d_ws, size_t ws_size, hipStream_t stream) {
  static int grid = 0;
  if (grid == 0) {
    if (n_in != 22 || out_size != T * DM || ws_size < WS_END) { fprintf(stderr, "kernel_launch: unexpected shapes: n_in %d out %d ws %zu (need %zu)\n", n_in, out_size, ws_size, (size_t)WS_END); grid = -1; return; }
    int dev = 0, cus = 0, per_cu = 0;
    (void)hipGetDevice(&dev); (void)hipDeviceGetAttribute(&cus, hipDeviceAttributeMultiprocessorCount, dev);
    if (LDS_BYTES > 0 && hipFuncSetAttribute((const void*)fwd_megakernel, hipFuncAttributeMaxDynamicSharedMemorySize, LDS_BYTES) != hipSuccess) { fprintf(stderr, "kernel_launch: hipFuncSetAttribute failed\n"); grid = -1; return; }
    if (hipOccupancyMaxActiveBlocksPerMultiprocessor(&per_cu, (const void*)fwd_megakernel, NWAVES * 64, LDS_BYTES) != hipSuccess || per_cu < 1) { fprintf(stderr, "kernel_launch: occupancy query says %d\n", per_cu); per_cu = 1; }
    (void)hipGetLastError();
    grid = cus * 1;
    fprintf(stderr, "kernel_launch: grid %d (cus %d, per_cu %d)\n", grid, cus, per_cu);
  }
  if (grid < 0) return;
  Args a; memset(&a, 0, sizeof(a));
  for (int i = 0; i < 22; ++i) a.in[i] = (const float*)d_in[i];
  a.out = (float*)d_out; a.ws = (unsigned char*)d_ws;
  for (int f = 0; f < 32; ++f) { a.inv_mla[f] = (float)pow((double)500000.0f, -(double)(2 * f) / 64.0); a.inv_ax[f] = (float)pow((double)10000.0f, -(double)(2 * f) / 64.0); }
  for (int f = 0; f < 8; ++f) a.inv_swa[f] = (float)pow((double)500000.0f, -(double)(2 * f) / 16.0);
  if (hipMemsetAsync(d_ws, 0, 16384, stream) != hipSuccess) { fprintf(stderr, "kernel_launch: memset failed\n"); return; }
  void* args[] = {&a};
#ifdef PROBE_PLAIN
  hipLaunchKernelGGL(fwd_megakernel, dim3(grid), dim3(NWAVES * 64), LDS_BYTES, stream, a); hipError_t e = hipPeekAtLastError();
#else
  hipError_t e = hipLaunchCooperativeKernel((const void*)fwd_megakernel, dim3(grid), dim3(NWAVES * 64), args, LDS_BYTES, stream);
#endif
  if (e != hipSuccess) fprintf(stderr, "kernel_launch: cooperative launch failed: %s (grid %d)\n", hipGetErrorString(e), grid);
}
```

Before: 4.512 ms.

## Fuse RMSNorm into residual GEMM epilogues and restructure weight conversion and attention pipelining

Residual-add epilogues now also write a bf16 copy of the new activations and accumulate per-row sums of squares with atomics. The following up-projection and QKV GEMM epilogues apply the 1/rms scale to their outputs. The norm gains are folded into the transposed weights during conversion, so the separate norm phases and their grid barriers go away. It also software-pipelines the weight transpose with register double buffering, moves the layer-1 weight conversion into the prologue, adds a two-tile KV prefetch to the dense attention loop, and tweaks barrier frequency in QK^T. The workspace map is relocated and several repeat/probe macros are added.

```diff
diff --git a/kernel.hip b/kernel.hip
--- a/kernel.hip
+++ b/kernel.hip
@@ -73,15 +73,16 @@
 
 template <int ACT  > struct EpiB {
     static constexpr bool PERM = true, AFTER_DRAIN = false;
-    bf16_t* O; int ldc;
+    bf16_t* O; int ldc; const float* rowss; float inv_n, eps;
     __device__ __forceinline__ void operator()(const f32x4 (&acc)[2][2][4][2], const Unit& u, int wr, int wc, int fr, int fq) const {
         const int row0 = u.pm * BM + wr * 64 + fr; const int col0 = u.pn * BM + wc * 32 + 8 * fq;
 #pragma unroll
         for (int ai = 0; ai < 2; ++ai)
 #pragma unroll
             for (int m = 0; m < 4; ++m) { bf16_t* rowp = O + (size_t)(row0 + ai * HALF + m * 16) * ldc + col0;
-#pragma unroll
-                for (int bj = 0; bj < 2; ++bj) { f32x4 v0 = acc[ai][bj][m][0], v1 = acc[ai][bj][m][1];
+                const float rs = rowss ? 1.0f / sqrtf(rowss[row0 + ai * HALF + m * 16] * inv_n + eps) : 1.0f;
+#pragma unroll
+                for (int bj = 0; bj < 2; ++bj) { f32x4 v0 = acc[ai][bj][m][0] * rs, v1 = acc[ai][bj][m][1] * rs;
                     if (ACT == 2) {
 #pragma unroll
                         for (int e = 0; e < 4; ++e) { float a = fmaxf(v0[e], 0.f), b = fmaxf(v1[e], 0.f); v0[e] = a * a; v1[e] = b * b; } }
@@ -104,10 +105,31 @@
                     for (int n = 0; n < 2; ++n) { const f32x4 b = *(const f32x4*)(base + off + bj * HALF + 4 * n); *(f32x4*)(out + off + bj * HALF + 4 * n) = b + acc[ai][bj][m][n]; } }
     }
 };
+struct EpiResN {
+    static constexpr bool PERM = true, AFTER_DRAIN = false;
+    const float* base; float* out; bf16_t* xn; float* rowss; int ldc;
+    __device__ __forceinline__ void operator()(const f32x4 (&acc)[2][2][4][2], const Unit& u, int wr, int wc, int fr, int fq) const {
+        const int row0 = u.pm * BM + wr * 64 + fr; const int col0 = u.pn * BM + wc * 32 + 8 * fq;
+#pragma unroll
+        for (int ai = 0; ai < 2; ++ai)
+#pragma unroll
+            for (int m = 0; m < 4; ++m) { const int row = row0 + ai * HALF + m * 16; const size_t off = (size_t)row * ldc + col0; float ss = 0.f;
+#pragma unroll
+                for (int bj = 0; bj < 2; ++bj) { f32x4 o[2];
+#pragma unroll
+                    for (int n = 0; n < 2; ++n) { const f32x4 b = *(const f32x4*)(base + off + bj * HALF + 4 * n); o[n] = b + acc[ai][bj][m][n]; *(f32x4*)(out + off + bj * HALF + 4 * n) = o[n];
+                        ss += (o[n][0] * o[n][0] + o[n][1] * o[n][1]) + (o[n][2] * o[n][2] + o[n][3] * o[n][3]); }
+                    u32x4 w; w.x = cvt_pk_bf16(o[0][0], o[0][1]); w.y = cvt_pk_bf16(o[0][2], o[0][3]); w.z = cvt_pk_bf16(o[1][0], o[1][1]); w.w = cvt_pk_bf16(o[1][2], o[1][3]);
+                    *(u32x4*)(xn + off + bj * HALF) = w; }
+                ss += __shfl_xor(ss, 16); ss += __shfl_xor(ss, 32);
+                if (fq == 0) atomicAdd(rowss + row, ss); }
+    }
+};
 
 template <class Epi, class Sched, bool ALIGN_EPI = false, bool SP2 = false>
 __device__ __forceinline__ void gemm_phase(PG8_LAS unsigned char* lds, const Gemm g, const Sched& S, const Epi& E) {
-    const int tid = threadIdx.x, wid = __builtin_amdgcn_readfirstlane(tid >> 6), lane = tid & 63, wr = wid >> 2, wc = wid & 3, fr = lane & 15, fq = lane >> 4;
+    int tid = threadIdx.x; asm volatile("" : "+v"(tid));
+    const int wid = __builtin_amdgcn_readfirstlane(tid >> 6), lane = tid & 63, wr = wid >> 2, wc = wid & 3, fr = lane & 15, fq = lane >> 4;
     const int K = g.K, nt = K / BK;
     unsigned voffA[2], voffB[2];
 #pragma unroll
@@ -281,7 +303,7 @@
     bf16x8 b1 = *reinterpret_cast<const bf16x8*>(Ks + kb[e] + g * 128 + 32 * DK * 2);
     p0 = __builtin_amdgcn_mfma_f32_32x32x16_bf16(b0, qr[d0], p0, 0, 0, 0);
     p1 = __builtin_amdgcn_mfma_f32_32x32x16_bf16(b1, qr[d0], p1, 0, 0, 0);
-    if (DK > 128 && (d0 & 3) == 3) SBAR(); }
+    if (DK > 128 && (d0 & 1) == 1) SBAR(); }
 }
 template <int NCB> __device__ __forceinline__ int v_st(int k, int c) { const int kk = (k & ~0xC) | ((k & 4) << 1) | ((k & 8) >> 1); return ((kk >> 3) * NCB + (c >> 5)) * 512 + ((kk & 7) * 32 + (c & 31)) * 2; }
 __device__ __forceinline__ int v_rd_base(int lane) { return ((lane & 3) << 3) | (((lane >> 2) & 3) << 6) | (((lane >> 4) & 1) << 5) | (((lane >> 5) & 1) << 8); }
@@ -329,15 +351,17 @@
   int kb[4];
 #pragma unroll
   for (int e = 0; e < 4; ++e) kb[e] = kswz<DK>(r32, (e * 16 + hi * 8) * 2);
-  bf16x8 ks[NKC], vs[NVC];
-#define SLOAD(k0) do { if constexpr (SWA) { static_assert(!SWA || (NKC == 1 && NVC == 1 && DK == DV), "SWA path: one chunk per thread"); \
+  bf16x8 ks[NKC], vs[NVC], ks2[NKC], vs2[NVC];
+#define SLOADX(ks, vs, k0) do { if constexpr (SWA) { static_assert(!SWA || (NKC == 1 && NVC == 1 && DK == DV), "SWA path: one chunk per thread"); \
       const int kr_ = min(max((k0) + krow0, 0), seq - 1) - krow0; const char* Kt = (const char*)Kh + (long)kr_ * (DK * 2); const char* Vt = (const char*)Vh + (long)kr_ * (DV * 2); \
       vs[0] = *reinterpret_cast<const bf16x8*>(Vt + voff[0]); ks[0] = *reinterpret_cast<const bf16x8*>(Kt + koff[0]); } \
     else { const char* Kt = (const char*)Kh + (long)(k0) * (DK * 2); const char* Vt = (const char*)Vh + (long)(k0) * (DV * 2); \
       _Pragma("unroll") for (int i = 0; i < NVC; ++i) vs[i] = *reinterpret_cast<const bf16x8*>(Vt + voff[i]); \
       _Pragma("unroll") for (int i = 0; i < NKC; ++i) ks[i] = *reinterpret_cast<const bf16x8*>(Kt + koff[i]); } } while (0)
-#define SWRITE(b) do { _Pragma("unroll") for (int i = 0; i < NVC; ++i) *(bf16x8*)(V_lds + (b) * SHM_V + vdst[i]) = vs[i]; \
+#define SWRITEX(ks, vs, b) do { _Pragma("unroll") for (int i = 0; i < NVC; ++i) *(bf16x8*)(V_lds + (b) * SHM_V + vdst[i]) = vs[i]; \
     _Pragma("unroll") for (int i = 0; i < NKC; ++i) *(bf16x8*)(K_lds + (b) * SHM_K + kdst[i]) = ks[i]; } while (0)
+#define SLOAD(k0) SLOADX(ks, vs, k0)
+#define SWRITE(b) SWRITEX(ks, vs, b)
 #define SWAIT() asm volatile("s_waitcnt vmcnt(0)" ::: "memory")
 #define RESC(a) do { if (__any((a) < 1.f)) { if (hi == 0) al_l[r32] = (a); asm volatile("s_waitcnt lgkmcnt(0)" ::: "memory"); \
     _Pragma("unroll") for (int d = 0; d < NCB; ++d) _Pragma("unroll") for (int r = 0; r < 16; ++r) o[d][r] *= al_l[crow(r, hi)]; } } while (0)
@@ -372,17 +396,22 @@
   finishSM(pB0, pB1, alB, l_reg, pa0, pa1, pa2, pa3); SBAR();
   pv_all<NCB>(o, vb0 + SHM_V, pa0, pa1, pa2, pa3);
   } else {
-    SLOAD(kstart); SWAIT(); SWRITE(0); __syncthreads();
-    for (int j = 0; j < NT; ++j) {
-      const int bsel = j & 1;
-      if (j + 1 < NT) SLOAD(kstart + (j + 1) * KVBLK);
-      SBAR(); qkt<DK>(pA0, pA1, K_lds + bsel * SHM_K, kb, qr); MASK(pA0, pA1, kstart + j * KVBLK); partialSM(pA0, pA1, m_reg, mnA, alA, C, thr_raw);
-      RESC(alA);
-      finishSM(pA0, pA1, alA, l_reg, pa0, pa1, pa2, pa3); SBAR();
-      pv_all<NCB>(o, vb0 + bsel * SHM_V, pa0, pa1, pa2, pa3);
-      if (j + 1 < NT) { SWAIT(); SWRITE(bsel ^ 1); }
+#define TILE(bsel, jj) do { SBAR(); qkt<DK>(pA0, pA1, K_lds + (bsel) * SHM_K, kb, qr); MASK(pA0, pA1, kstart + (jj) * KVBLK); partialSM(pA0, pA1, m_reg, mnA, alA, C, thr_raw); \
+      RESC(alA); finishSM(pA0, pA1, alA, l_reg, pa0, pa1, pa2, pa3); SBAR(); pv_all<NCB>(o, vb0 + (bsel) * SHM_V, pa0, pa1, pa2, pa3); SBAR(); } while (0)
+    SLOADX(ks, vs, kstart); SBAR(); SLOADX(ks2, vs2, kstart + KVBLK); SBAR();
+    SWRITEX(ks, vs, 0); SBAR();
+    SLOADX(ks, vs, kstart + 2 * KVBLK); SBAR();
+    __syncthreads();
+    for (int j = 0; j < NT; j += 2) {
+      TILE(0, j);
+      SWRITEX(ks2, vs2, 1); SBAR();
+      if (j + 3 < NT) { SLOADX(ks2, vs2, kstart + (j + 3) * KVBLK); } SBAR();
       __syncthreads();
-    }
+      TILE(1, j + 1);
+      if (j + 2 < NT) { SWRITEX(ks, vs, 0); SBAR(); if (j + 4 < NT) { SLOADX(ks, vs, kstart + (j + 4) * KVBLK); } SBAR(); }
+      __syncthreads();
+    }
+#undef TILE
   }
   if (hi == 0) li_l[r32] = l_reg; asm volatile("s_waitcnt lgkmcnt(0)" ::: "memory");
   float rli[16];
@@ -400,6 +429,8 @@
       const u32x4 v = *(const u32x4*)(stg + row * DV + ch * 8); *(u32x4*)(Ow + (long)row * ldo + ch * 8) = v; } }
   __syncthreads();
 #undef SLOAD
+#undef SLOADX
+#undef SWRITEX
 #undef SWRITE
 #undef SWAIT
 #undef RESC
@@ -420,17 +451,19 @@
 constexpr float EPS = 1e-6f;
 constexpr size_t MiB = 1u << 20;
 constexpr size_t WS_WIN = 1 * MiB, WS_WUQ = 11 * MiB, WS_WUKV = 13 * MiB, WS_WOE = 14 * MiB, WS_WUP = 22 * MiB, WS_WDN = 54 * MiB;
-constexpr size_t WS_WQKV = 1 * MiB, WS_WOO = 14 * MiB;
+constexpr size_t WS_WQKV = 487 * MiB, WS_WOO = 497 * MiB;
 constexpr size_t WS_TMLA = 86 * MiB, WS_TAX = 88 * MiB, WS_TSWA = 92 * MiB;
 constexpr size_t WS_XN = 93 * MiB;
-constexpr size_t WS_MRG = WS_XN;
+constexpr size_t WS_ROWSS = 64 * 1024;
 constexpr size_t AB = 157 * MiB;
+constexpr size_t WS_MRG = AB;
 constexpr size_t WS_U = AB;
 constexpr size_t WS_PROJ = AB, WS_KVR = AB, WS_QAR = AB + 80 * MiB, WS_CQN = AB + 128 * MiB, WS_CKVN = AB + 144 * MiB, WS_KR = AB + 152 * MiB, WS_QG = AB + 154 * MiB,
                  WS_KG = AB + 186 * MiB, WS_VG = AB + 194 * MiB, WS_QA = AB + 202 * MiB, WS_KA = AB + 250 * MiB, WS_VA = AB + 298 * MiB;
 constexpr size_t WS_SQ = AB + 80 * MiB, WS_SK = AB + 144 * MiB, WS_SV = AB + 152 * MiB;
 constexpr size_t WS_END = AB + 330 * MiB;
-static_assert(WS_END <= 512 * MiB && WS_U + 256 * MiB <= 512 * MiB, "workspace map");
+static_assert(WS_END <= WS_WQKV && WS_WOO + 8 * MiB <= 512 * MiB && WS_U + 256 * MiB <= WS_WQKV, "workspace map");
+constexpr size_t WS_NEED = 505 * MiB;
 #ifdef PROBE_NOLDS
 constexpr int LDS_BYTES = 0;
 #else
@@ -529,17 +562,34 @@
 
 struct Ctx { int lane, wave, gw, NGW, G, vcu; unsigned char* ws; };
 
-__device__ __forceinline__ void transpose_item(const float* W, int K, int N, bf16* WT, LAS float* scr, int item, int lane) {
-  const int nblk = N / 32, kb = item / nblk, nb = item % nblk, k0 = 64 * kb, n0 = 32 * nb;
-#pragma unroll 8
-  for (int i = 0; i < 32; ++i) { const int kk = 2 * i + (lane >> 5); scr[kk * 33 + (lane & 31)] = W[(size_t)(k0 + kk) * N + n0 + (lane & 31)]; }
-  asm volatile("s_waitcnt lgkmcnt(0)" ::: "memory");
-  const int c = lane & 7;
-#pragma unroll
-  for (int j = 0; j < 4; ++j) { const int n = (lane >> 3) + 8 * j; const LAS float* s = scr + (8 * c) * 33 + n;
-    v4u o; o.x = cvtpk2(s[0 * 33], s[1 * 33]); o.y = cvtpk2(s[2 * 33], s[3 * 33]); o.z = cvtpk2(s[4 * 33], s[5 * 33]); o.w = cvtpk2(s[6 * 33], s[7 * 33]);
-    *(v4u*)(WT + (size_t)(n0 + n) * K + k0 + 8 * c) = o; }
-  asm volatile("s_waitcnt lgkmcnt(0)" ::: "memory");
+__device__ __forceinline__ void transpose_stream(const float* __restrict__ W, const int K, const int N, bf16* __restrict__ WT, LAS float* scr, const int first, const int items, const int stride, const int lane, const float* __restrict__ gain) {
+  const int nblk = N / 32, half = lane >> 5, l31 = lane & 31;
+  float cur[32], nxt[32];
+  if (first >= items) return;
+#define TS_LOAD(dst, item_) do { const int kb_ = (item_) / nblk, nb_ = (item_) % nblk; const float* p_ = W + (size_t)(64 * kb_ + half) * N + 32 * nb_ + l31; \
+    _Pragma("unroll") for (int i = 0; i < 32; ++i) dst[i] = p_[(size_t)(2 * i) * N]; } while (0)
+  TS_LOAD(cur, first);
+  for (int it = first; it < items; it += stride) {
+    const bool more = it + stride < items;
+    if (more) TS_LOAD(nxt, it + stride);
+    const int kb = it / nblk, nb = it % nblk, k0 = 64 * kb, n0 = 32 * nb;
+    if (gain) {
+#pragma unroll
+      for (int i = 0; i < 32; ++i) cur[i] *= gain[k0 + 2 * i + half]; }
+#pragma unroll
+    for (int i = 0; i < 32; ++i) scr[(2 * i + half) * 33 + l31] = cur[i];
+    asm volatile("s_waitcnt lgkmcnt(0)" ::: "memory");
+    const int c = lane & 7;
+#pragma unroll
+    for (int j = 0; j < 4; ++j) { const int n = (lane >> 3) + 8 * j; const LAS float* s = scr + (8 * c) * 33 + n;
+      v4u o; o.x = cvtpk2(s[0 * 33], s[1 * 33]); o.y = cvtpk2(s[2 * 33], s[3 * 33]); o.z = cvtpk2(s[4 * 33], s[5 * 33]); o.w = cvtpk2(s[6 * 33], s[7 * 33]);
+      *(v4u*)(WT + (size_t)(n0 + n) * K + k0 + 8 * c) = o; }
+    asm volatile("s_waitcnt lgkmcnt(0)" ::: "memory");
+    if (more) {
+#pragma unroll
+      for (int i = 0; i < 32; ++i) cur[i] = nxt[i]; }
+  }
+#undef TS_LOAD
 }
 __device__ __forceinline__ void rms_row(const float* xrow, const float* gain, bf16* orow, int lane) {
   f32x4 v[8]; float s = 0.f;
@@ -562,12 +612,13 @@
   LAS float* scr = (LAS float*)(lds + c.wave * 16384);
   unsigned char* ws = c.ws;
   int base = 0;
-#define DO_W(inidx, K_, N_, off, srcoff) do { const int items = ((K_) / 64) * ((N_) / 32); const float* W = a.in[inidx] + (srcoff); bf16* WT = (bf16*)(ws + (off)); \
+#define DO_W(inidx, K_, N_, off, srcoff, gain_) do { const int items = ((K_) / 64) * ((N_) / 32); const float* W = a.in[inidx] + (srcoff); bf16* WT = (bf16*)(ws + (off)); \
     const int first = (c.gw - (base % c.NGW) + c.NGW) % c.NGW; \
-    for (int it = first; it < items; it += c.NGW) transpose_item(W, (K_), (N_), WT, scr, it, c.lane); \
+    transpose_stream(W, (K_), (N_), WT, scr, first, items, c.NGW, c.lane, (gain_)); \
     base += items; } while (0)
-  DO_W(2, DM, EVEN_IN, WS_WIN, 0); DO_W(5, 512, 1536, WS_WUQ, 0); DO_W(6, 256, 2048, WS_WUKV, 0); DO_W(12, DM, DM, WS_WOE, 0);
-  DO_W(20, DM, DFF, WS_WUP, 0); DO_W(21, DFF, DM, WS_WDN, 0);
+  DO_W(2, DM, EVEN_IN, WS_WIN, 0, nullptr); DO_W(5, 512, 1536, WS_WUQ, 0, nullptr); DO_W(6, 256, 2048, WS_WUKV, 0, nullptr); DO_W(12, DM, DM, WS_WOE, 0, nullptr);
+  DO_W(20, DM, DFF, WS_WUP, 0, a.in[19]); DO_W(21, DFF, DM, WS_WDN, 0, nullptr);
+  DO_W(14, DM, ODD_IN, WS_WQKV, 0, a.in[13]); DO_W(18, DM, DM, WS_WOO, 0, nullptr);
 #undef DO_W
   { v4u* z = (v4u*)((bf16*)(ws + WS_WIN) + (size_t)EVEN_IN * DM); const int n16 = (EVEN_IN_P - EVEN_IN) * DM / 8;
     for (int i = c.gw * 64 + c.lane; i < n16; i += c.NGW * 64) z[i] = (v4u){0u, 0u, 0u, 0u}; }
@@ -583,11 +634,11 @@
   LAS float* scr = (LAS float*)(lds + c.wave * 16384);
   unsigned char* ws = c.ws;
   int base = 0;
-#define DO_W(inidx, K_, N_, off, srcoff) do { const int items = ((K_) / 64) * ((N_) / 32); const float* W = a.in[inidx] + (srcoff); bf16* WT = (bf16*)(ws + (off)); \
+#define DO_W(inidx, K_, N_, off, srcoff, gain_) do { const int items = ((K_) / 64) * ((N_) / 32); const float* W = a.in[inidx] + (srcoff); bf16* WT = (bf16*)(ws + (off)); \
     const int first = (c.gw - (base % c.NGW) + c.NGW) % c.NGW; \
-    for (int it = first; it < items; it += c.NGW) transpose_item(W, (K_), (N_), WT, scr, it, c.lane); \
+    transpose_stream(W, (K_), (N_), WT, scr, first, items, c.NGW, c.lane, (gain_)); \
     base += items; } while (0)
-  DO_W(14, DM, ODD_IN, WS_WQKV, 0); DO_W(18, DM, DM, WS_WOO, 0); DO_W(20, DM, DFF, WS_WUP, (size_t)DM * DFF); DO_W(21, DFF, DM, WS_WDN, (size_t)DM * DFF);
+  DO_W(20, DM, DFF, WS_WUP, (size_t)DM * DFF, a.in[19] + DM); DO_W(21, DFF, DM, WS_WDN, (size_t)DM * DFF, nullptr);
 #undef DO_W
 }
 __device__ __forceinline__ void post_proj(const Ctx& c, const Args& a) {
@@ -712,6 +763,30 @@
     pg8::gemm_phase<EPI_T, pg8::StaticOrder, true, true>(ldsl, g_, S_, (epi)); } while (0)
 #endif
 
+#ifndef REP_THIN2
+#define REP_THIN2 1
+#endif
+#ifndef REP_THIN3
+#define REP_THIN3 1
+#endif
+#ifndef REP_SWA
+#define REP_SWA 1
+#endif
+#ifndef REP_PRO
+#define REP_PRO 1
+#endif
+#ifndef REP_THIN
+#define REP_THIN 1
+#endif
+#ifndef REP_MLA
+#define REP_MLA 1
+#endif
+#ifndef REP_GQA
+#define REP_GQA 1
+#endif
+#ifndef REP_UP
+#define REP_UP 1
+#endif
 __global__ void __launch_bounds__(NWAVES * 64, 2) fwd_megakernel(Args a) {
   extern __shared__ __attribute__((aligned(16))) unsigned char lds[];
 #ifdef NO_SYNC
@@ -734,28 +809,30 @@
 #define SEAM() do { xcd_barrier(xbar); MKCTX(); } while (0)
 #endif
   unsigned char* ws = a.ws;
-  float* X = a.out;
+  float* X = a.out; float* RSS = (float*)(a.ws + WS_ROWSS);
 
 #ifndef NO_PRO
   prologue(c, a, ldsl);
+
 #endif
   grid.sync(); MKCTX();
-  { pg8::EpiB<0> E{(pg8::bf16_t*)(ws + WS_PROJ), EVEN_IN_P}; GEMM_PHASE(pg8::EpiB<0>, E, WS_XN, WS_WIN, EVEN_IN_P, DM); }
+  { pg8::EpiB<0> E{(pg8::bf16_t*)(ws + WS_PROJ), EVEN_IN_P, nullptr, 0.f, 0.f}; GEMM_PHASE(pg8::EpiB<0>, E, WS_XN, WS_WIN, EVEN_IN_P, DM); }
   SEAM();
 #ifndef NO_POST
-  post_proj(c, a);
-#endif
-  SEAM();
-  { pg8::EpiB<0> E{(pg8::bf16_t*)(ws + WS_QAR), 1536}; GEMM_PHASE(pg8::EpiB<0>, E, WS_CQN, WS_WUQ, 1536, 512); }
-  { pg8::EpiB<0> E{(pg8::bf16_t*)(ws + WS_KVR), 2048}; GEMM_PHASE(pg8::EpiB<0>, E, WS_CKVN, WS_WUKV, 2048, 256); }
+  for (int rep = 0; rep < REP_THIN; ++rep) { MKCTX(); post_proj(c, a); }
+#endif
+  SEAM();
+  { pg8::EpiB<0> E{(pg8::bf16_t*)(ws + WS_QAR), 1536, nullptr, 0.f, 0.f}; GEMM_PHASE(pg8::EpiB<0>, E, WS_CQN, WS_WUQ, 1536, 512); }
+  { pg8::EpiB<0> E{(pg8::bf16_t*)(ws + WS_KVR), 2048, nullptr, 0.f, 0.f}; GEMM_PHASE(pg8::EpiB<0>, E, WS_CKVN, WS_WUKV, 2048, 256); }
   SEAM();
 #ifndef NO_POST
-  post_mla(c, a);
+  for (int rep = 0; rep < REP_THIN2; ++rep) { MKCTX(); post_mla(c, a); }
 #endif
   SEAM();
   {
     constexpr float L2E = 1.4426950408889634f;
     const int nper = (512 + c.G - 1) / c.G;
+    for (int rep = 0; rep < REP_MLA; ++rep)
     for (int i = 0; i < nper; ++i) {
       const int u = c.vcu * nper + i; if (u >= 512) break;
       int tid = threadIdx.x; asm volatile("" : "+v"(tid)); const int wid = tid >> 6, lane = tid & 63, r32 = lane & 31;
@@ -769,6 +846,7 @@
       att::attn_unit<192, 128, false, false>(Q, K, V, O, 2048, 0, SEQ / 64, 0, SEQ, 0, -1e30f, 0.f, sc * L2E, 8.f / sc, (char*)lds);
 #endif
     }
+    for (int rep = 0; rep < REP_GQA; ++rep)
     for (int i = 0; i < nper; ++i) {
       const int u = c.vcu * nper + i; if (u >= 512) break;
       int tid = threadIdx.x; asm volatile("" : "+v"(tid)); const int wid = tid >> 6, lane = tid & 63, r32 = lane & 31;
@@ -779,37 +857,36 @@
       const att::bf16* V = (const att::bf16*)(ws + WS_VG) + (size_t)(b * 2 + kvh) * SEQ * 128;
       att::bf16* O = (att::bf16*)(ws + WS_MRG) + ((size_t)b * SEQ + qb * 256 + wid * 32) * 2048 + 1024 + h * 128;
 #ifndef NO_A128
-      att::attn_unit<128, 128, false, true>(Q, K, V, O, 2048, 0, SEQ / 64, 0, SEQ, 0, -1e30f, 0.f, sc * L2E, 8.f / sc, (char*)lds);
+      att::attn_unit<128, 128, false, false>(Q, K, V, O, 2048, 0, SEQ / 64, 0, SEQ, 0, -1e30f, 0.f, sc * L2E, 8.f / sc, (char*)lds);
 #endif
     }
   }
   SEAM();
-  { pg8::EpiRes E{a.in[0], X, DM}; GEMM_PHASE(pg8::EpiRes, E, WS_MRG, WS_WOE, DM, DM); }
+  { pg8::EpiResN E{a.in[0], X, (pg8::bf16_t*)(ws + WS_XN), RSS, DM}; GEMM_PHASE(pg8::EpiResN, E, WS_MRG, WS_WOE, DM, DM); }
+  SEAM();
+  { pg8::EpiB<2> E{(pg8::bf16_t*)(ws + WS_U), DFF, RSS, 1.f / DM, EPS}; GEMM_PHASE(pg8::EpiB<2>, E, WS_XN, WS_WUP, DFF, DM); }
+#if REP_UP > 1
+  MKCTX(); { pg8::EpiB<2> E{(pg8::bf16_t*)(ws + WS_U), DFF, RSS, 1.f / DM, EPS}; GEMM_PHASE(pg8::EpiB<2>, E, WS_XN, WS_WUP, DFF, DM); }
+#endif
+  SEAM();
+#ifdef REP_DN
+  { pg8::EpiB<0> E{(pg8::bf16_t*)(ws + AB + 256 * MiB), DM, nullptr, 0.f, 0.f}; GEMM_PHASE(pg8::EpiB<0>, E, WS_U, WS_WDN, DM, DFF); } MKCTX();
+#endif
+  { pg8::EpiResN E{X, X, (pg8::bf16_t*)(ws + WS_XN), RSS + T, DM}; GEMM_PHASE(pg8::EpiResN, E, WS_U, WS_WDN, DM, DFF); }
+  SEAM();
+  { pg8::EpiB<0> E{(pg8::bf16_t*)(ws + WS_PROJ), ODD_IN, RSS + T, 1.f / DM, EPS}; GEMM_PHASE(pg8::EpiB<0>, E, WS_XN, WS_WQKV, ODD_IN, DM); }
   SEAM();
 #ifndef NO_POST
-  norm_phase(c, X, a.in[19], (bf16*)(ws + WS_XN));
-#endif
-  SEAM();
-  { pg8::EpiB<2> E{(pg8::bf16_t*)(ws + WS_U), DFF}; GEMM_PHASE(pg8::EpiB<2>, E, WS_XN, WS_WUP, DFF, DM); }
-  SEAM();
-  { pg8::EpiRes E{X, X, DM}; GEMM_PHASE(pg8::EpiRes, E, WS_U, WS_WDN, DM, DFF); }
-  SEAM();
+  for (int rep = 0; rep < REP_THIN3; ++rep) { MKCTX(); post_qkv(c, a); }
+#endif
 #ifndef NO_PRO
-  convert_layer1(c, a, ldsl);
-#endif
-#ifndef NO_POST
-  norm_phase(c, X, a.in[13], (bf16*)(ws + WS_XN));
-#endif
-  SEAM();
-  { pg8::EpiB<0> E{(pg8::bf16_t*)(ws + WS_PROJ), ODD_IN}; GEMM_PHASE(pg8::EpiB<0>, E, WS_XN, WS_WQKV, ODD_IN, DM); }
-  SEAM();
-#ifndef NO_POST
-  post_qkv(c, a);
+  MKCTX(); convert_layer1(c, a, ldsl);
 #endif
   SEAM();
   {
     constexpr float L2E = 1.4426950408889634f; const float sc = 0.125f;
     const int nper = (2048 + c.G - 1) / c.G;
+    for (int rep = 0; rep < REP_SWA; ++rep)
     for (int i = 0; i < nper; ++i) {
       const int u = c.vcu * nper + i; if (u >= 2048) break;
       int tid = threadIdx.x; asm volatile("" : "+v"(tid)); const int wid = tid >> 6, lane = tid & 63, r32 = lane & 31;
@@ -825,21 +902,32 @@
     }
   }
   SEAM();
-  { pg8::EpiRes E{X, X, DM}; GEMM_PHASE(pg8::EpiRes, E, WS_MRG, WS_WOO, DM, DM); }
-  SEAM();
-#ifndef NO_POST
-  norm_phase(c, X, a.in[19] + DM, (bf16*)(ws + WS_XN));
-#endif
-  SEAM();
-  { pg8::EpiB<2> E{(pg8::bf16_t*)(ws + WS_U), DFF}; GEMM_PHASE(pg8::EpiB<2>, E, WS_XN, WS_WUP, DFF, DM); }
-  SEAM();
+  { pg8::EpiResN E{X, X, (pg8::bf16_t*)(ws + WS_XN), RSS + 2 * T, DM}; GEMM_PHASE(pg8::EpiResN, E, WS_MRG, WS_WOO, DM, DM); }
+  SEAM();
+  { pg8::EpiB<2> E{(pg8::bf16_t*)(ws + WS_U), DFF, RSS + 2 * T, 1.f / DM, EPS}; GEMM_PHASE(pg8::EpiB<2>, E, WS_XN, WS_WUP, DFF, DM); }
+#if REP_UP > 1
+  MKCTX(); { pg8::EpiB<2> E{(pg8::bf16_t*)(ws + WS_U), DFF, RSS + 2 * T, 1.f / DM, EPS}; GEMM_PHASE(pg8::EpiB<2>, E, WS_XN, WS_WUP, DFF, DM); }
+#endif
+  SEAM();
+#ifdef REP_DN
+  { pg8::EpiB<0> E{(pg8::bf16_t*)(ws + AB + 256 * MiB), DM, nullptr, 0.f, 0.f}; GEMM_PHASE(pg8::EpiB<0>, E, WS_U, WS_WDN, DM, DFF); } MKCTX();
+#endif
   { pg8::EpiRes E{X, X, DM}; GEMM_PHASE(pg8::EpiRes, E, WS_U, WS_WDN, DM, DFF); }
 }
 
+#ifdef PROBE_PRO_KERNEL
+__global__ void __launch_bounds__(NWAVES * 64, 2) probe_prologue(Args a) {
+  extern __shared__ __attribute__((aligned(16))) unsigned char lds[];
+  LAS unsigned char* ldsl = (LAS unsigned char*)lds;
+  Ctx c; { int t_ = threadIdx.x; c.lane = t_ & 63; c.wave = __builtin_amdgcn_readfirstlane(t_ >> 6); c.G = gridDim.x; c.vcu = blockIdx.x; c.gw = blockIdx.x * NWAVES + c.wave; c.NGW = c.G * NWAVES; c.ws = a.ws; }
+  prologue(c, a, ldsl);
+  convert_layer1(c, a, ldsl);
+}
+#endif
 extern "C" void kernel_launch(void* const* d_in, const int* in_sizes, int n_in, void* d_out, int out_size, void* d_ws, size_t ws_size, hipStream_t stream) {
   static int grid = 0;
   if (grid == 0) {
-    if (n_in != 22 || out_size != T * DM || ws_size < WS_END) { fprintf(stderr, "kernel_launch: unexpected shapes: n_in %d out %d ws %zu (need %zu)\n", n_in, out_size, ws_size, (size_t)WS_END); grid = -1; return; }
+    if (n_in != 22 || out_size != T * DM || ws_size < WS_NEED) { fprintf(stderr, "kernel_launch: unexpected shapes: n_in %d out %d ws %zu (need %zu)\n", n_in, out_size, ws_size, (size_t)WS_NEED); grid = -1; return; }
     int dev = 0, cus = 0, per_cu = 0;
     (void)hipGetDevice(&dev); (void)hipDeviceGetAttribute(&cus, hipDeviceAttributeMultiprocessorCount, dev);
     if (LDS_BYTES > 0 && hipFuncSetAttribute((const void*)fwd_megakernel, hipFuncAttributeMaxDynamicSharedMemorySize, LDS_BYTES) != hipSuccess) { fprintf(stderr, "kernel_launch: hipFuncSetAttribute failed\n"); grid = -1; return; }
@@ -854,7 +942,11 @@
   a.out = (float*)d_out; a.ws = (unsigned char*)d_ws;
   for (int f = 0; f < 32; ++f) { a.inv_mla[f] = (float)pow((double)500000.0f, -(double)(2 * f) / 64.0); a.inv_ax[f] = (float)pow((double)10000.0f, -(double)(2 * f) / 64.0); }
   for (int f = 0; f < 8; ++f) a.inv_swa[f] = (float)pow((double)500000.0f, -(double)(2 * f) / 16.0);
-  if (hipMemsetAsync(d_ws, 0, 16384, stream) != hipSuccess) { fprintf(stderr, "kernel_launch: memset failed\n"); return; }
+  if (hipMemsetAsync(d_ws, 0, 512 * 1024, stream) != hipSuccess) { fprintf(stderr, "kernel_launch: memset failed\n"); return; }
+#ifdef PROBE_PRO_KERNEL
+  (void)hipFuncSetAttribute((const void*)probe_prologue, hipFuncAttributeMaxDynamicSharedMemorySize, LDS_BYTES);
+  hipLaunchKernelGGL(probe_prologue, dim3(grid), dim3(NWAVES * 64), LDS_BYTES, stream, a);
+#endif
   void* args[] = {&a};
 #ifdef PROBE_PLAIN
   hipLaunchKernelGGL(fwd_megakernel, dim3(grid), dim3(NWAVES * 64), LDS_BYTES, stream, a); hipError_t e = hipPeekAtLastError();
```

Result: no change. 4.498 ms (-0.3%).
